# Kernel optimization log

Hardware: AMD Instinct MI355X
Metric: run time of the kernel (lower is better)

## Reference

```python
"""One inference step of a hybrid diffusion / flow-matching trunk (DEPTH layers) for two groups of requests sharing the same weights.

Layer pattern: even layers = RWKV-7 time mixing (head group A) and gated DeltaNet (head group B) as parallel head groups (one combined input projection, one output projection); odd layers = multi-scale pooling mixer. Every layer then has a SwiGLU FFN. Each sub-layer: RMSNorm -> adaLN (shift, scale) -> mixer -> gated residual. One final RMSNorm.

Inputs:
  x_prompt    (BATCH, SEQ, D_MODEL)           context tokens of new requests (modulated by c_ctx)
  x_sample    (DEC_BATCH, DEC_SEQ, D_MODEL)   noisy latent tokens, grid width GRID_W
  state_rwkv  (DEC_BATCH, N_AB, 2, H_A, HEAD_A, HEAD_A)   final context RWKV-7 states [fwd, bwd], (value, key) layout
  state_delta (DEC_BATCH, N_AB, 2, H_B, HEAD_B, HEAD_B)   final context gated-DeltaNet states [fwd, bwd], (key, value) layout
  c (DEC_BATCH, D_MODEL) conditioning, c_ctx (D_MODEL,) learned context modulation vector, then weights.
Outputs (tuple):
  y_prompt        (BATCH, SEQ, D_MODEL)
  y_sample        (DEC_BATCH, DEC_SEQ, D_MODEL)
  new_state_rwkv  (BATCH, N_AB, 2, H_A, HEAD_A, HEAD_A)
  new_state_delta (BATCH, N_AB, 2, H_B, HEAD_B, HEAD_B)
"""
import jax, jax.numpy as jnp
from jax import lax
import numpy as np

D_MODEL = 2048
BATCH = 16
SEQ = 256
DEPTH = 4
DEC_BATCH = 8
DEC_SEQ = 1024

GRID_W = 64
N_AB = (DEPTH + 1) // 2
N_POOL = DEPTH // 2
C_A = D_MODEL // 2
HEAD_A = 64
H_A = C_A // HEAD_A
DECAY_LORA = 64
ICLR_LORA = 64
GATE_LORA = 160
C_B = D_MODEL // 2
HEAD_B = 128
H_B = C_B // HEAD_B
CONV_W = 3
CHUNK = 64
C_PA = 3 * C_A + 2 * DECAY_LORA + 2 * ICLR_LORA + GATE_LORA
C_PB = 4 * C_B + 4 * H_B
C_IN = C_PA + C_PB
POOL_WINDOWS = (2, 4, 8, 16)
N_POOL_GROUPS = 4
C_G = D_MODEL // N_POOL_GROUPS
D_FF = ((8 * D_MODEL + 3 * 256 - 1) // (3 * 256)) * 256
RMS_EPS = 1e-6
GN_EPS = 64e-5


def _rmsnorm(x, w):
    xf = x.astype(jnp.float32)
    y = xf * lax.rsqrt(jnp.mean(xf * xf, -1, keepdims=True) + RMS_EPS)
    return (y * w.astype(jnp.float32)).astype(x.dtype)


def _l2norm(x, eps):
    return x * lax.rsqrt(jnp.sum(x * x, -1, keepdims=True) + eps)


def _from_prev(x, axis):
    pad = [(0, 0)] * x.ndim
    pad[axis] = (1, 0)
    return lax.slice_in_dim(jnp.pad(x, pad), 0, x.shape[axis], axis=axis)


def _from_next(x, axis):
    pad = [(0, 0)] * x.ndim
    pad[axis] = (0, 1)
    return lax.slice_in_dim(jnp.pad(x, pad), 1, x.shape[axis] + 1, axis=axis)


def _token_shift(p, grid):
    b, t, ch = p.shape
    if grid:
        rows = t // GRID_W
        p4 = p.reshape(b, rows, GRID_W, ch // 4, 4)
        s = jnp.stack([_from_prev(p4[..., 0], 2), _from_next(p4[..., 1], 2),
                       _from_prev(p4[..., 2], 1), _from_next(p4[..., 3], 1)], -1)
    else:
        p2 = p.reshape(b, t, ch // 2, 2)
        s = jnp.stack([_from_prev(p2[..., 0], 1), _from_next(p2[..., 1], 1)], -1)
    return s.reshape(b, t, ch)


def _centred_dwconv(x, w):
    t = x.shape[1]
    half = CONV_W // 2
    xp = jnp.pad(x, ((0, 0), (half, CONV_W - 1 - half), (0, 0)))
    return sum(xp[:, j:j + t] * w[j] for j in range(CONV_W))


def _groupnorm_heads(y, w, b):
    mu = jnp.mean(y, -1, keepdims=True)
    var = jnp.mean(jnp.square(y - mu), -1, keepdims=True)
    return (y - mu) * lax.rsqrt(var + GN_EPS) * w + b


def _rwkv7_scan(r, w, k, v, a, bb, s0, reverse):
    def step(S, inp):
        r_t, w_t, k_t, v_t, a_t, b_t = inp
        sa = jnp.einsum('bhvk,bhk->bhv', S, a_t)
        S = S * w_t[:, :, None, :] + sa[..., None] * b_t[:, :, None, :] + v_t[..., None] * k_t[:, :, None, :]
        return S, jnp.einsum('bhvk,bhk->bhv', S, r_t)
    xs = tuple(jnp.moveaxis(z, 1, 0) for z in (r, w, k, v, a, bb))
    S, ys = lax.scan(step, s0, xs, reverse=reverse)
    return jnp.moveaxis(ys, 0, 1), S


def _gdn_chunked(q, k, v, g, beta, s0):
    bn, t, h, dk = q.shape
    dv = v.shape[-1]
    n = t // CHUNK

    def blk(z):
        return jnp.moveaxis(z.reshape(bn, n, CHUNK, *z.shape[2:]), 3, 2)
    q = blk(q) * (dk ** -0.5)
    k = blk(k)
    v = blk(v)
    beta = blk(beta)
    g = jnp.cumsum(blk(g), axis=-1)
    idx = jnp.arange(CHUNK)
    incl = idx[:, None] >= idx[None, :]
    strict = idx[:, None] > idx[None, :]
    decay = jnp.exp(jnp.where(incl, g[..., :, None] - g[..., None, :], -jnp.inf))
    kb = k * beta[..., None]
    lmat = jnp.einsum('bnhik,bnhjk->bnhij', kb, k) * decay * strict
    amat = lmat + jnp.eye(CHUNK, dtype=lmat.dtype)
    rhs = jnp.concatenate([v * beta[..., None], kb * jnp.exp(g)[..., None]], -1)
    sol = lax.linalg.triangular_solve(amat, rhs, left_side=True, lower=True, unit_diagonal=True)
    u, wy = sol[..., :dv], sol[..., dv:]
    attn = jnp.einsum('bnhik,bnhjk->bnhij', q, k) * decay
    qg = q * jnp.exp(g)[..., None]
    g_last = g[..., -1]
    k_dec = k * jnp.exp(g_last[..., None] - g)[..., None]

    def step(S, inp):
        qg_c, w_c, u_c, attn_c, kd_c, gl_c = inp
        v_new = u_c - jnp.einsum('bhck,bhkv->bhcv', w_c, S)
        o = jnp.einsum('bhck,bhkv->bhcv', qg_c, S) + jnp.einsum('bhij,bhjv->bhiv', attn_c, v_new)
        S = S * jnp.exp(gl_c)[..., None, None] + jnp.einsum('bhck,bhcv->bhkv', kd_c, v_new)
        return S, o
    xs = tuple(jnp.moveaxis(z, 1, 0) for z in (qg, wy, u, attn, k_dec, g_last))
    S, o = lax.scan(step, s0, xs)
    o = jnp.transpose(o, (1, 0, 3, 2, 4)).reshape(bn, t, h, dv)
    return o, S


def _mixer_ab(h, grid, s_rwkv0, s_delta0, w_in, w_out, mu, w0, w2, a0, a2, g2, k_k, k_a, r_k,
              ln_w, ln_b, conv_w, a_log, dt_bias, gn_w):
    f32 = jnp.float32
    b, t, _ = h.shape
    p = h @ w_in
    pa = p[..., :C_PA]
    pa = (pa + (_token_shift(pa, grid) - pa) * mu).astype(f32)
    r, k, v, w_lo, a_lo, g_lo = jnp.split(
        pa, [C_A, 2 * C_A, 3 * C_A, 3 * C_A + 2 * DECAY_LORA, 3 * C_A + 2 * DECAY_LORA + 2 * ICLR_LORA], -1)
    w_lo = jnp.tanh(w_lo.reshape(b, t, 2, DECAY_LORA))
    a_lo = a_lo.reshape(b, t, 2, ICLR_LORA)
    w_log = -jax.nn.softplus(-(w0 + jnp.einsum('btdr,drc->btdc', w_lo, w2))) - 0.5
    decay = jnp.exp(-jnp.exp(w_log))
    iclr = jax.nn.sigmoid(a0 + jnp.einsum('btdr,drc->btdc', a_lo, a2))
    gate = jax.nn.sigmoid(g_lo) @ g2

    def heads(z):
        return z.reshape(b, t, H_A, HEAD_A)
    kk = _l2norm(heads(k * k_k), 1e-12)
    rh, vh = heads(r), heads(v)
    lnw, lnb = ln_w.reshape(H_A, HEAD_A), ln_b.reshape(H_A, HEAD_A)
    ys, fin_a = [], []
    for d in range(2):
        k_d = heads(k * (1 + (iclr[:, :, d] - 1) * k_a))
        y_d, s_d = _rwkv7_scan(rh, heads(decay[:, :, d]), k_d, vh, -kk, kk * heads(iclr[:, :, d]),
                               s_rwkv0[:, d].astype(f32), d == 1)
        ys.append(_groupnorm_heads(y_d, lnw, lnb) + jnp.sum(rh * k_d * r_k, -1, keepdims=True) * vh)
        fin_a.append(s_d)
    o_a = (ys[0] + ys[1]).reshape(b, t, C_A) * gate
    pb = p[..., C_PA:]
    qkv = jax.nn.silu(_centred_dwconv(pb[..., :3 * C_B], conv_w)).astype(f32)
    qd, kd, vd = jnp.split(qkv, 3, -1)
    qd = _l2norm(qd.reshape(b, t, H_B, HEAD_B), 1e-6)
    kd = _l2norm(kd.reshape(b, t, H_B, HEAD_B), 1e-6)
    vd = vd.reshape(b, t, H_B, HEAD_B)
    z = pb[..., 3 * C_B:4 * C_B].astype(f32).reshape(b, t, H_B, HEAD_B)
    beta = jax.nn.sigmoid(pb[..., 4 * C_B:4 * C_B + 2 * H_B].astype(f32)).reshape(b, t, 2, H_B)
    alpha = pb[..., 4 * C_B + 2 * H_B:].astype(f32).reshape(b, t, 2, H_B)
    g_log = -jnp.exp(a_log) * jax.nn.softplus(alpha + dt_bias)
    o_f, s_f = _gdn_chunked(qd, kd, vd, g_log[:, :, 0], beta[:, :, 0], s_delta0[:, 0].astype(f32))
    fl = lambda u_: jnp.flip(u_, 1)
    o_r, s_r = _gdn_chunked(fl(qd), fl(kd), fl(vd), fl(g_log[:, :, 1]), fl(beta[:, :, 1]),
                            s_delta0[:, 1].astype(f32))
    o_bd = o_f + fl(o_r)
    o_bd = o_bd * lax.rsqrt(jnp.mean(o_bd * o_bd, -1, keepdims=True) + RMS_EPS) * gn_w * jax.nn.silu(z)
    o_b = o_bd.reshape(b, t, C_B)
    out = jnp.concatenate([o_a, o_b], -1).astype(h.dtype) @ w_out
    return out, jnp.stack(fin_a, 1).astype(h.dtype), jnp.stack([s_f, s_r], 1).astype(h.dtype)


def _multiscale_pool(h, w_pool, scale):
    f32 = jnp.float32
    b, t, _ = h.shape
    hf = h.astype(f32)
    cs = jnp.pad(jnp.cumsum(hf, 1), ((0, 0), (1, 0), (0, 0)))
    pos = jnp.arange(t)
    means = []
    for gi, win in enumerate(POOL_WINDOWS):
        lo = jnp.clip(pos - win // 2, 0, t)
        hi = jnp.clip(pos - win // 2 + win, 0, t)
        cg = cs[..., gi * C_G:(gi + 1) * C_G]
        s = jnp.take(cg, hi, axis=1) - jnp.take(cg, lo, axis=1)
        means.append(s / (hi - lo).astype(f32)[:, None])
    p = jnp.stack(means, 2) - hf.reshape(b, t, N_POOL_GROUPS, C_G)
    y = jnp.einsum('btgc,gce->btge', p, w_pool).reshape(b, t, D_MODEL)
    return (y * scale).astype(h.dtype)


def _swiglu(h, wg, wu, wd):
    return (jax.nn.silu(h @ wg) * (h @ wu)) @ wd


def _trunk(x, cond, grid, s_rwkv0, s_delta0, shared, ab, pool, keep_state):
    mod_w, mod_b, norm_mix_w, norm_ffn_w, norm_final_w, w_gate, w_up, w_down = shared
    pool_w, pool_scale = pool
    cond_act = jax.nn.silu(cond)
    st_r, st_d = [], []
    for l in range(DEPTH):
        mod = (cond_act @ mod_w[l] + mod_b[l]).reshape(cond.shape[0], 1, 6, D_MODEL)
        shift_m, scale_m, gate_m, shift_f, scale_f, gate_f = (mod[:, :, j] for j in range(6))
        h = _rmsnorm(x, norm_mix_w[l]) * (1 + scale_m) + shift_m
        i = l // 2
        if l % 2 == 0:
            out, s_r, s_d = _mixer_ab(h, grid, s_rwkv0[:, i], s_delta0[:, i], *(prm[i] for prm in ab))
            if keep_state:
                st_r.append(s_r)
                st_d.append(s_d)
        else:
            out = _multiscale_pool(h, pool_w[i], pool_scale[i])
        x = x + gate_m * out
        h = _rmsnorm(x, norm_ffn_w[l]) * (1 + scale_f) + shift_f
        x = x + gate_f * _swiglu(h, w_gate[l], w_up[l], w_down[l])
    y = _rmsnorm(x, norm_final_w)
    if keep_state:
        return y, jnp.stack(st_r, 1), jnp.stack(st_d, 1)
    return y, None, None


def setup_inputs(seed: int = 0) -> dict:
    key = jax.random.key(seed)
    ks = iter(jax.random.split(key, 48))
    f32 = jnp.float32
    D = D_MODEL

    def nrm(shape, s):
        return jax.random.normal(next(ks), shape, f32) * s

    def uni(shape, lo, hi):
        return jax.random.uniform(next(ks), shape, f32, minval=lo, maxval=hi)

    dt = jnp.exp(uni((N_AB, 2, H_B), float(np.log(1e-3)), float(np.log(1e-1))))
    return {
        'x_prompt': nrm((BATCH, SEQ, D), 1.0),
        'x_sample': nrm((DEC_BATCH, DEC_SEQ, D), 1.0),
        'state_rwkv': nrm((DEC_BATCH, N_AB, 2, H_A, HEAD_A, HEAD_A), 1.0),
        'state_delta': nrm((DEC_BATCH, N_AB, 2, H_B, HEAD_B, HEAD_B), 0.3),
        'c': nrm((DEC_BATCH, D), 1.0),
        'c_ctx': nrm((D,), 1.0),
        'mod_w': nrm((DEPTH, D, 6 * D), 0.5 * D ** -0.5),
        'mod_b': nrm((DEPTH, 6 * D), 0.02),
        'norm_mix_w': 1.0 + nrm((DEPTH, D), 0.05),
        'norm_ffn_w': 1.0 + nrm((DEPTH, D), 0.05),
        'norm_final_w': 1.0 + nrm((D,), 0.05),
        'ab_w_in': nrm((N_AB, D, C_IN), D ** -0.5),
        'ab_w_out': nrm((N_AB, C_A + C_B, D), (C_A + C_B) ** -0.5),
        'rwkv_mu': uni((N_AB, C_PA), 0.0, 1.0),
        'rwkv_w0': uni((N_AB, 2, C_A), -6.0, -1.0),
        'rwkv_w2': nrm((N_AB, 2, DECAY_LORA, C_A), 0.1 * DECAY_LORA ** -0.5),
        'rwkv_a0': nrm((N_AB, 2, C_A), 0.1),
        'rwkv_a2': nrm((N_AB, 2, ICLR_LORA, C_A), 0.5 * ICLR_LORA ** -0.5),
        'rwkv_g2': nrm((N_AB, GATE_LORA, C_A), GATE_LORA ** -0.5),
        'rwkv_k_k': 0.85 + nrm((N_AB, C_A), 0.05),
        'rwkv_k_a': 1.0 + nrm((N_AB, C_A), 0.05),
        'rwkv_r_k': nrm((N_AB, H_A, HEAD_A), 0.1),
        'rwkv_ln_w': 1.0 + nrm((N_AB, C_A), 0.05),
        'rwkv_ln_b': nrm((N_AB, C_A), 0.01),
        'gdn_conv_w': nrm((N_AB, CONV_W, 3 * C_B), CONV_W ** -0.5),
        'gdn_a_log': jnp.log(uni((N_AB, 2, H_B), 1.0, 16.0)),
        'gdn_dt_bias': dt + jnp.log(-jnp.expm1(-dt)),
        'gdn_norm_w': 1.0 + nrm((N_AB, HEAD_B), 0.05),
        'pool_w': nrm((N_POOL, N_POOL_GROUPS, C_G, C_G), C_G ** -0.5),
        'pool_scale': 1.0 + nrm((N_POOL, D), 0.1),
        'ffn_w_gate': nrm((DEPTH, D, D_FF), D ** -0.5),
        'ffn_w_up': nrm((DEPTH, D, D_FF), D ** -0.5),
        'ffn_w_down': nrm((DEPTH, D_FF, D), D_FF ** -0.5),
    }


def reference(x_prompt, x_sample, state_rwkv, state_delta, c, c_ctx, mod_w, mod_b, norm_mix_w,
              norm_ffn_w, norm_final_w, ab_w_in, ab_w_out, rwkv_mu, rwkv_w0, rwkv_w2, rwkv_a0, rwkv_a2,
              rwkv_g2, rwkv_k_k, rwkv_k_a, rwkv_r_k, rwkv_ln_w, rwkv_ln_b, gdn_conv_w, gdn_a_log,
              gdn_dt_bias, gdn_norm_w, pool_w, pool_scale, ffn_w_gate, ffn_w_up, ffn_w_down):
    shared = (mod_w, mod_b, norm_mix_w, norm_ffn_w, norm_final_w, ffn_w_gate, ffn_w_up, ffn_w_down)
    ab = (ab_w_in, ab_w_out, rwkv_mu, rwkv_w0, rwkv_w2, rwkv_a0, rwkv_a2, rwkv_g2, rwkv_k_k, rwkv_k_a,
          rwkv_r_k, rwkv_ln_w, rwkv_ln_b, gdn_conv_w, gdn_a_log, gdn_dt_bias, gdn_norm_w)
    pool = (pool_w, pool_scale)
    bp = x_prompt.shape[0]
    zero_r = jnp.zeros((bp, N_AB, 2, H_A, HEAD_A, HEAD_A), x_prompt.dtype)
    zero_d = jnp.zeros((bp, N_AB, 2, H_B, HEAD_B, HEAD_B), x_prompt.dtype)
    y_prompt, new_state_rwkv, new_state_delta = _trunk(x_prompt, c_ctx[None, :], False, zero_r, zero_d,
                                                       shared, ab, pool, True)
    y_sample, _, _ = _trunk(x_sample, c, True, state_rwkv, state_delta, shared, ab, pool, False)
    return (y_prompt, y_sample, new_state_rwkv, new_state_delta)
```

## Files before the change

kernel.hip:

```cpp
#include <hip/hip_runtime.h>
#include <cstdio>
#include <cstdint>

namespace pg8 {
#define PG8_LAS __attribute__((address_space(3)))
typedef unsigned short bf16_t;
typedef short bf16x8 __attribute__((ext_vector_type(8)));
typedef float f32x4 __attribute__((ext_vector_type(4)));
typedef unsigned u32x4 __attribute__((ext_vector_type(4)));
constexpr int BM = 256, BK = 64, HALF = 128, HTB = HALF * BK * 2  , STAGE_BYTES = 8 * HTB, NXCD = 8, WGM = 8;

__host__ __device__ __forceinline__ int lds_byte(int r, int c) { const int st = (r >> 4) * 2 + (c >> 5), rr = r & 15, cc = c & 31, ob = rr * 64 + cc * 2; return st * 1024 + (ob ^ (((ob >> 9) & 1) << 5)); }
__host__ __device__ __forceinline__ void stage_rc(int b, int& R, int& C) { const int st = b / 1024, sb = b % 1024, swz = sb ^ (((sb >> 9) & 1) << 5); R = (st >> 1) * 16 + swz / 64; C = (st & 1) * 32 + (swz % 64) / 2; }
__host__ __device__ __forceinline__ int perm32(int rho) { const int n = rho >> 4, i = rho & 15; return 8 * (i >> 2) + 4 * n + (i & 3); }

struct Unit { int pm, pn; };
struct Gemm { const bf16_t* A; const bf16_t* Bt; int M, N, K, lda, ldb, gsh, gk; };

struct StaticOrder {
    int nM, nN, nwg, G, c;
    __host__ __device__ void init(int M, int N, int G_, int c_) { nM = M / BM; nN = N / BM; nwg = nM * nN; G = G_; c = c_; }
    __host__ __device__ bool next(int i, Unit& u) const {
        const long L = (long)i * G + c; if (L >= nwg) return false;
        int wgid = (int)L; { const int q = nwg / NXCD, r = nwg % NXCD, xcd = wgid % NXCD, off = wgid / NXCD; wgid = (xcd < r ? xcd * (q + 1) : r * (q + 1) + (xcd - r) * q) + off; }
        const int nig = WGM * nN, gid = wgid / nig, fm = gid * WGM, gsz = (nM - fm) < WGM ? (nM - fm) : WGM;
        u.pm = fm + ((wgid % nig) % gsz); u.pn = (wgid % nig) / gsz; return true;
    }
    __device__ __forceinline__ void a_ready(const Unit&) const {}
    __device__ __forceinline__ void done(const Unit&) const {}
};

__device__ __forceinline__ unsigned cvt_pk_bf16(float lo, float hi) { unsigned r; asm volatile("v_cvt_pk_bf16_f32 %0, %1, %2" : "=v"(r) : "v"(lo), "v"(hi)); return r; }

__device__ __forceinline__ int cond_of_panel(int pm) { return pm < 16 ? 0 : 1 + ((pm - 16) >> 2); }

struct EpiBf16 {
    static constexpr bool PERM = true, AFTER_DRAIN = false;
    bf16_t* O; int ldc;
    __device__ __forceinline__ void operator()(const f32x4 (&acc)[2][2][4][2], const Unit& u, int wr, int wc, int fr, int fq) const {
        const int row0 = u.pm * BM + wr * 64 + fr; const int col0 = u.pn * BM + wc * 32 + 8 * fq;
#pragma unroll
        for (int ai = 0; ai < 2; ++ai)
#pragma unroll
            for (int m = 0; m < 4; ++m) { bf16_t* rowp = O + (size_t)(row0 + ai * HALF + m * 16) * ldc + col0;
#pragma unroll
                for (int bj = 0; bj < 2; ++bj) { const f32x4 v0 = acc[ai][bj][m][0], v1 = acc[ai][bj][m][1];
                    u32x4 w; w.x = cvt_pk_bf16(v0[0], v0[1]); w.y = cvt_pk_bf16(v0[2], v0[3]); w.z = cvt_pk_bf16(v1[0], v1[1]); w.w = cvt_pk_bf16(v1[2], v1[3]);
                    *(u32x4*)(rowp + bj * HALF) = w; } }
    }
};
struct EpiSwiGLU {
    static constexpr bool PERM = true, AFTER_DRAIN = false;
    bf16_t* O; int ldc;
    __device__ __forceinline__ void operator()(const f32x4 (&acc)[2][2][4][2], const Unit& u, int wr, int wc, int fr, int fq) const {
        const int row0 = u.pm * BM + wr * 64 + fr; const int col0 = u.pn * HALF + wc * 32 + 8 * fq;
#pragma unroll
        for (int ai = 0; ai < 2; ++ai)
#pragma unroll
            for (int m = 0; m < 4; ++m) { bf16_t* rowp = O + (size_t)(row0 + ai * HALF + m * 16) * ldc + col0;
                float o[8];
#pragma unroll
                for (int n = 0; n < 2; ++n)
#pragma unroll
                    for (int e = 0; e < 4; ++e) { const float gte = acc[ai][0][m][n][e], up = acc[ai][1][m][n][e]; o[n * 4 + e] = gte * __builtin_amdgcn_rcpf(1.0f + __expf(-gte)) * up; }
                u32x4 w; w.x = cvt_pk_bf16(o[0], o[1]); w.y = cvt_pk_bf16(o[2], o[3]); w.z = cvt_pk_bf16(o[4], o[5]); w.w = cvt_pk_bf16(o[6], o[7]);
                *(u32x4*)rowp = w; }
    }
};
struct EpiResid {
    static constexpr bool PERM = false, AFTER_DRAIN = false;
    const float* xin_p; const float* xin_s; float* xout; const float* gate  ; const float* cscale;
    __device__ __forceinline__ void operator()(const f32x4 (&acc)[2][2][4][2], const Unit& u, int wr, int wc, int fr, int fq) const {
        const int row0 = u.pm * BM + wr * 64 + fr, col0 = u.pn * BM + wc * 32 + 4 * fq;
        const float* gp = gate + (size_t)cond_of_panel(u.pm) * 12288 + col0;
        f32x4 gv[2][2];
#pragma unroll
        for (int bj = 0; bj < 2; ++bj)
#pragma unroll
            for (int n = 0; n < 2; ++n) { gv[bj][n] = *(const f32x4*)(gp + bj * HALF + n * 16); if (cscale) gv[bj][n] = gv[bj][n] * *(const f32x4*)(cscale + col0 + bj * HALF + n * 16); }
#pragma unroll
        for (int ai = 0; ai < 2; ++ai)
#pragma unroll
            for (int m = 0; m < 4; ++m) { const int row = row0 + ai * HALF + m * 16;
                const float* xi = xin_p ? (row < 4096 ? xin_p + (size_t)row * 2048 : xin_s + (size_t)(row - 4096) * 2048) : xout + (size_t)row * 2048;
                float* xo = xout + (size_t)row * 2048;
#pragma unroll
                for (int bj = 0; bj < 2; ++bj)
#pragma unroll
                    for (int n = 0; n < 2; ++n) { const f32x4 xv = *(const f32x4*)(xi + col0 + bj * HALF + n * 16); *(f32x4*)(xo + col0 + bj * HALF + n * 16) = xv + gv[bj][n] * acc[ai][bj][m][n]; } }
    }
};

template <class Epi, class Sched, bool ALIGN_EPI = false, bool SP2 = false>
__device__ __forceinline__ void gemm_phase(PG8_LAS unsigned char* lds, const Gemm g, const Sched& S, const Epi& E) {
    const int tid = threadIdx.x, wid = __builtin_amdgcn_readfirstlane(tid >> 6), lane = tid & 63, wr = wid >> 2, wc = wid & 3, fr = lane & 15, fq = lane >> 4;
    const int K = g.K, nt = K / BK;
    unsigned voffA[2], voffB[2];
#pragma unroll
    for (int i = 0; i < 2; ++i) { int R, C; stage_rc(tid * 16 + i * 8192, R, C); const int Rb = Epi::PERM ? ((R & ~31) + perm32(R & 31)) : R;
        voffA[i] = (unsigned)(R * g.lda + C) * 2u; voffB[i] = (unsigned)(Rb * g.ldb + C) * 2u; }
    const size_t kstep = (size_t)(BK * 2);
    const size_t hstepA = (size_t)HALF * g.lda * 2, hstepB = (size_t)HALF * g.ldb * 2;
    const size_t tstepA = 2 * hstepA, tstepB = 2 * hstepB;
    const unsigned ldsw = (unsigned)wid * 1024u;
    const int aoff = lds_byte(wr * 64 + fr, fq * 8), boff = lds_byte(wc * 32 + fr, fq * 8);
#define PG8_SA(b, h) (((b) * 2 + (h)) * HTB)
#define PG8_SB(b, h) ((4 + (b) * 2 + (h)) * HTB)
#define PG8_STAGE(bufoff, gbase, voff) do { _Pragma("unroll") for (int _i = 0; _i < 2; ++_i) \
        __builtin_amdgcn_global_load_lds((const unsigned*)((const char*)(gbase) + (voff)[_i]), (PG8_LAS unsigned*)(lds + (bufoff) + ldsw + _i * 8192), 16, 0, 0); } while (0)
#define PG8_LDA(dst, b, h) do { _Pragma("unroll") for (int m = 0; m < 4; ++m) _Pragma("unroll") for (int k = 0; k < 2; ++k) dst[m][k] = *(const PG8_LAS bf16x8*)(lds + PG8_SA(b, h) + aoff + m * 2048 + k * 1024); } while (0)
#define PG8_LDB(dst, b, h) do { _Pragma("unroll") for (int n = 0; n < 2; ++n) _Pragma("unroll") for (int k = 0; k < 2; ++k) dst[n][k] = *(const PG8_LAS bf16x8*)(lds + PG8_SB(b, h) + boff + n * 2048 + k * 1024); } while (0)
#define PG8_MMA(ai, bj, At, Bt) do { __builtin_amdgcn_s_setprio(1); _Pragma("unroll") for (int m = 0; m < 4; ++m) _Pragma("unroll") for (int n = 0; n < 2; ++n) _Pragma("unroll") for (int k = 0; k < 2; ++k) \
        acc[ai][bj][m][n] = __builtin_amdgcn_mfma_f32_16x16x32_bf16(Bt[n][k], At[m][k], acc[ai][bj][m][n], 0, 0, 0); __builtin_amdgcn_s_setprio(0); } while (0)
#define PG8_WAIT_V(n) asm volatile("s_waitcnt vmcnt(" #n ")" ::: "memory")
#define PG8_WAIT_L(n) asm volatile("s_waitcnt lgkmcnt(" #n ")" ::: "memory")
#define PG8_BAR __builtin_amdgcn_s_barrier()
#define PG8_SCHED __builtin_amdgcn_sched_barrier(0)
    Unit cur, nxt; int ui = 0;
    if (!S.next(0, cur)) return;
    f32x4 acc[2][2][4][2];
#pragma unroll
    for (int a = 0; a < 2; ++a)
#pragma unroll
        for (int b = 0; b < 2; ++b)
#pragma unroll
            for (int m = 0; m < 4; ++m)
#pragma unroll
                for (int n = 0; n < 2; ++n) acc[a][b][m][n] = (f32x4){0.f, 0.f, 0.f, 0.f};
    bf16x8 At[4][2], B0[2][2], B1[2][2];
    const char* cA = (const char*)g.A + (size_t)cur.pm * tstepA + (size_t)((cur.pn >> g.gsh) * g.gk) * 2; const char* cB = (const char*)g.Bt + (size_t)cur.pn * tstepB;
    S.a_ready(cur);
    if constexpr (SP2) {
        PG8_STAGE(PG8_SB(0, 0), cB, voffB); PG8_STAGE(PG8_SB(0, 1), cB + hstepB, voffB); PG8_STAGE(PG8_SA(0, 0), cA, voffA); PG8_STAGE(PG8_SA(0, 1), cA + hstepA, voffA);
        if (wr == 1) PG8_BAR;
        PG8_WAIT_V(2); PG8_BAR;
        PG8_STAGE(PG8_SB(1, 0), cB + kstep, voffB); PG8_STAGE(PG8_SA(1, 0), cA + kstep, voffA); PG8_STAGE(PG8_SB(1, 1), cB + hstepB + kstep, voffB);
        PG8_WAIT_V(6); PG8_BAR;
    } else {
        PG8_STAGE(PG8_SB(0, 0), cB, voffB); PG8_STAGE(PG8_SA(0, 0), cA, voffA); PG8_STAGE(PG8_SB(0, 1), cB + hstepB, voffB); PG8_STAGE(PG8_SA(0, 1), cA + hstepA, voffA);
        if (wr == 1) PG8_BAR;
        PG8_WAIT_V(4); PG8_BAR;
        PG8_STAGE(PG8_SB(1, 0), cB + kstep, voffB); PG8_STAGE(PG8_SA(1, 0), cA + kstep, voffA); PG8_STAGE(PG8_SB(1, 1), cB + hstepB + kstep, voffB);
        PG8_WAIT_V(6); PG8_BAR;
    }
    for (;;) {
        const bool has_next = S.next(ui + 1, nxt);
        const char* nA = has_next ? (const char*)g.A + (size_t)nxt.pm * tstepA + (size_t)((nxt.pn >> g.gsh) * g.gk) * 2 : cA; const char* nB = has_next ? (const char*)g.Bt + (size_t)nxt.pn * tstepB : cB;
        for (int t = 0; t < nt; t += 2) {
            const bool last = (t == nt - 2);
            const char* a1 = cA + (size_t)(t + 1) * kstep;
            const char* a2 = last ? nA : cA + (size_t)(t + 2) * kstep; const char* b2 = last ? nB : cB + (size_t)(t + 2) * kstep;
            const char* a3 = a2 + kstep; const char* b3 = b2 + kstep;
            if (last && has_next) S.a_ready(nxt);
            if constexpr (SP2) {
            PG8_LDB(B0, 0, 0); PG8_LDB(B1, 0, 1); PG8_SCHED; PG8_LDA(At, 0, 0); PG8_STAGE(PG8_SA(1, 1), a1 + hstepA, voffA);
            PG8_WAIT_V(8); PG8_WAIT_L(0); PG8_BAR; PG8_MMA(0, 0, At, B0); PG8_MMA(0, 1, At, B1); PG8_BAR; PG8_SCHED;
            PG8_LDA(At, 0, 1); PG8_STAGE(PG8_SB(0, 0), b2, voffB); PG8_STAGE(PG8_SB(0, 1), b2 + hstepB, voffB); PG8_STAGE(PG8_SA(0, 0), a2, voffA);
            PG8_WAIT_V(8); PG8_WAIT_L(0); PG8_BAR; PG8_MMA(1, 0, At, B0); PG8_MMA(1, 1, At, B1); PG8_BAR; PG8_SCHED;
            PG8_LDB(B0, 1, 0); PG8_LDB(B1, 1, 1); PG8_SCHED; PG8_LDA(At, 1, 0); PG8_STAGE(PG8_SA(0, 1), a2 + hstepA, voffA);
            PG8_WAIT_V(8); PG8_WAIT_L(0); PG8_BAR; PG8_MMA(0, 0, At, B0); PG8_MMA(0, 1, At, B1); PG8_BAR; PG8_SCHED;
            PG8_LDA(At, 1, 1); PG8_STAGE(PG8_SB(1, 0), b3, voffB); PG8_STAGE(PG8_SB(1, 1), b3 + hstepB, voffB); PG8_STAGE(PG8_SA(1, 0), a3, voffA);
            PG8_WAIT_V(8); PG8_WAIT_L(0); PG8_BAR; PG8_MMA(1, 0, At, B0); PG8_MMA(1, 1, At, B1); PG8_BAR; PG8_SCHED;
            } else {
            PG8_LDB(B0, 0, 0); PG8_SCHED; PG8_LDA(At, 0, 0); PG8_STAGE(PG8_SA(1, 1), a1 + hstepA, voffA);
            PG8_WAIT_L(8); PG8_BAR; PG8_WAIT_L(0); PG8_MMA(0, 0, At, B0); PG8_BAR; PG8_SCHED;
            PG8_LDB(B1, 0, 1); PG8_STAGE(PG8_SB(0, 0), b2, voffB);
            PG8_BAR; PG8_WAIT_L(0); PG8_MMA(0, 1, At, B1); PG8_BAR;
            PG8_LDA(At, 0, 1); PG8_STAGE(PG8_SA(0, 0), a2, voffA);
            PG8_BAR; PG8_WAIT_L(0); PG8_MMA(1, 0, At, B0); PG8_BAR; PG8_SCHED;
            PG8_STAGE(PG8_SB(0, 1), b2 + hstepB, voffB);
            PG8_WAIT_V(6); PG8_BAR; PG8_MMA(1, 1, At, B1); PG8_BAR;
            PG8_LDB(B0, 1, 0); PG8_SCHED; PG8_LDA(At, 1, 0); PG8_STAGE(PG8_SA(0, 1), a2 + hstepA, voffA);
            PG8_WAIT_L(8); PG8_BAR; PG8_WAIT_L(0); PG8_MMA(0, 0, At, B0); PG8_BAR; PG8_SCHED;
            PG8_LDB(B1, 1, 1); PG8_STAGE(PG8_SB(1, 0), b3, voffB);
            PG8_BAR; PG8_WAIT_L(0); PG8_MMA(0, 1, At, B1); PG8_BAR;
            PG8_LDA(At, 1, 1); PG8_STAGE(PG8_SA(1, 0), a3, voffA);
            PG8_BAR; PG8_WAIT_L(0); PG8_MMA(1, 0, At, B0); PG8_BAR; PG8_SCHED;
            PG8_STAGE(PG8_SB(1, 1), b3 + hstepB, voffB);
            PG8_WAIT_V(6); PG8_BAR; PG8_MMA(1, 1, At, B1); PG8_BAR;
            }
        }
        if constexpr (ALIGN_EPI) { if (wr == 0) PG8_BAR; }
        if constexpr (!Epi::AFTER_DRAIN) { E(acc, cur, wr, wc, fr, fq); S.done(cur); }
        if (!has_next) break;
#pragma unroll
        for (int a = 0; a < 2; ++a)
#pragma unroll
            for (int b = 0; b < 2; ++b)
#pragma unroll
                for (int m = 0; m < 4; ++m)
#pragma unroll
                    for (int n = 0; n < 2; ++n) acc[a][b][m][n] = (f32x4){0.f, 0.f, 0.f, 0.f};
        cur = nxt; cA = nA; cB = nB; ++ui;
        if constexpr (ALIGN_EPI) { if (wr == 1) PG8_BAR; }
    }
    PG8_WAIT_V(0);
    if constexpr (!ALIGN_EPI) { if (wr == 0) PG8_BAR; }
    PG8_BAR;
    if constexpr (Epi::AFTER_DRAIN) { E.fused(acc, cur, wr, wc, fr, fq, lds, wid, lane); S.done(cur); }
#undef PG8_SA
#undef PG8_SB
#undef PG8_STAGE
#undef PG8_LDA
#undef PG8_LDB
#undef PG8_MMA
#undef PG8_WAIT_V
#undef PG8_WAIT_L
#undef PG8_BAR
#undef PG8_SCHED
}
}

constexpr int D = 2048, NTOK = 12288, NPROMPT = 4096, DFF = 5632, PW = 7680  , CPA = 3488;
constexpr int NWAVES = 8, NTHR = 512;
constexpr int PC_GDN = 3072, PC_Z = 6144, PC_LORA = 7168, PC_BETA = 7584, PC_ALPHA = 7600;
constexpr float RMS_EPS = 1e-6f, GN_EPS = 64e-5f;

constexpr size_t MiB = 1u << 20;
constexpr size_t WS_CTL = 0, CTL_ZERO_BYTES = 1 * MiB;
constexpr size_t WS_MOD = 1 * MiB;
constexpr size_t WS_WIN = 3 * MiB;
constexpr size_t WS_WOUT = 63 * MiB;
constexpr size_t WS_WGU = 79 * MiB;
constexpr size_t WS_WDN = 255 * MiB;
constexpr size_t WS_WPOOL = 343 * MiB;
constexpr size_t WS_H = 347 * MiB;
constexpr size_t WS_O = 395 * MiB;
constexpr size_t WS_P = 443 * MiB;
constexpr size_t WS_SC = 623 * MiB;
constexpr size_t SC_ONE = 48 * MiB;
constexpr size_t WS_Y = 1247 * MiB;
constexpr size_t WS_SMALL = 1439 * MiB;
constexpr size_t WS_LORA = 1443 * MiB;
constexpr size_t WS_END = 1445 * MiB;
constexpr int CW_BAR = 4096;

constexpr int LDS_STAGE = 131072, LDS_MISC = LDS_STAGE + 320, LDS_BYTES = 147456;

#define GAS __attribute__((address_space(1)))
#define LAS __attribute__((address_space(3)))
typedef unsigned short bf16;
typedef unsigned v4u __attribute__((ext_vector_type(4)));
typedef unsigned v2u __attribute__((ext_vector_type(2)));
typedef float f32x4 __attribute__((ext_vector_type(4)));
typedef float f32x2 __attribute__((ext_vector_type(2)));
#define LDS_WAIT() asm volatile("s_waitcnt lgkmcnt(0)" ::: "memory")

__device__ __forceinline__ unsigned f2bf(float f) { unsigned u = __builtin_bit_cast(unsigned, f); return (u + 0x7fffu + ((u >> 16) & 1u)) >> 16; }
__device__ __forceinline__ unsigned pk2(float lo, float hi) { return f2bf(lo) | (f2bf(hi) << 16); }
__device__ __forceinline__ float bf2f(bf16 b) { return __builtin_bit_cast(float, (unsigned)b << 16); }
__device__ __forceinline__ float bflo(unsigned w) { return __builtin_bit_cast(float, w << 16); }
__device__ __forceinline__ float bfhi(unsigned w) { return __builtin_bit_cast(float, w & 0xffff0000u); }
__device__ __forceinline__ float sigmoidf_(float x) { return 1.0f / (1.0f + __expf(-x)); }
__device__ __forceinline__ float siluf_(float x) { return x / (1.0f + __expf(-x)); }
__device__ __forceinline__ float softplusf_(float x) { return x > 20.f ? x : log1pf(__expf(x)); }
__device__ __forceinline__ float wave_sum(float v) {
#pragma unroll
    for (int o = 1; o < 64; o <<= 1) v += __shfl_xor(v, o);
    return v;
}
__device__ __forceinline__ int opaque_tid() { int t = threadIdx.x; asm volatile("" : "+v"(t)); return t; }
__device__ __forceinline__ float rdl(float v, int k) { return __builtin_bit_cast(float, __builtin_amdgcn_readlane(__builtin_bit_cast(int, v), k)); }

#define XB_TMO      128
#define XB_XCNT(j)  (256  + 64 * (j))
#define XB_XSUB(j)  (1280 + 64 * (j))
#define XB_XGEN(j)  (2304 + 64 * (j))
#define XB_TOP      3328
#define XB_TOPGEN   3392
#define XCD_BAR_WORDS 3456
#define XB_SPIN_CAP (1u << 18)
__device__ __forceinline__ unsigned xb_ld(unsigned* p)              { return __hip_atomic_load(p, __ATOMIC_RELAXED, __HIP_MEMORY_SCOPE_AGENT); }
__device__ __forceinline__ unsigned xb_add(unsigned* p, unsigned v) { return __hip_atomic_fetch_add(p, v, __ATOMIC_RELAXED, __HIP_MEMORY_SCOPE_AGENT); }
__device__ __forceinline__ unsigned xb_xcc_id() { return (unsigned)__builtin_amdgcn_s_getreg((3 << 11) | 20) & 0xFu; }
#define XB_SPIN(cond, bar) do { unsigned _sp = 0; while (cond) { __builtin_amdgcn_s_sleep(1); \
    if ((++_sp & 255u) == 0u) { if (xb_ld(&(bar)[XB_TMO])) break; if (_sp > XB_SPIN_CAP) { atomicAdd(&(bar)[XB_TMO], 1u); break; } } } } while (0)
struct XcdBarrier { unsigned* bar; unsigned x; volatile LAS unsigned* st; };
__device__ __forceinline__ XcdBarrier xcd_barrier_post(unsigned* bar, volatile LAS unsigned* st) {
    XcdBarrier b; b.bar = bar; b.x = xb_xcc_id(); b.st = st;
    if (threadIdx.x == 0) (void)xb_add(&bar[XB_XCNT(b.x)], 1u);
    return b;
}
__device__ __forceinline__ void xcd_barrier_complete(unsigned* bar, unsigned x, unsigned& nloc, unsigned& nx) {
    const unsigned G = gridDim.x * gridDim.y * gridDim.z;
    unsigned sum, cnt, mine, sp = 0u;
    for (;;) {
        sum = 0u; cnt = 0u; mine = 0u;
#pragma unroll
        for (unsigned j = 0; j < 16; ++j) { const unsigned c = xb_ld(&bar[XB_XCNT(j)]); sum += c; cnt += (c > 0u) ? 1u : 0u; mine = (j == x) ? c : mine; }
        if (sum == G) break;
        __builtin_amdgcn_s_sleep(1);
        if ((++sp & 255u) == 0u) { if (xb_ld(&bar[XB_TMO])) break; if (sp > XB_SPIN_CAP) { atomicAdd(&bar[XB_TMO], 1u); break; } }
    }
    nloc = mine > 0u ? mine : 1u; nx = cnt > 0u ? cnt : 1u;
}
__device__ __forceinline__ void xcd_barrier(const XcdBarrier& b) {
    asm volatile("s_waitcnt vmcnt(0)" ::: "memory");
    __syncthreads();
    if (threadIdx.x == 0) {
        unsigned* bar = b.bar;
        __builtin_amdgcn_s_waitcnt(0);
        unsigned nloc = b.st[0], nx = b.st[1];
        if (nloc == 0u) { xcd_barrier_complete(bar, b.x, nloc, nx); b.st[0] = nloc; b.st[1] = nx; }
        const unsigned old = xb_add(&bar[XB_XSUB(b.x)], 1u);
        const unsigned gen = old / nloc;
        if (old + 1u == (gen + 1u) * nloc) {
            __builtin_amdgcn_fence(__ATOMIC_RELEASE, "agent");
            asm volatile("s_waitcnt vmcnt(0)" ::: "memory");
            const unsigned og = xb_add(&bar[XB_TOP], 1u);
            const unsigned tg = og / nx;
            if (og + 1u == (tg + 1u) * nx) xb_add(&bar[XB_TOPGEN], 1u);
            else XB_SPIN(xb_ld(&bar[XB_TOPGEN]) == tg, bar);
            __builtin_amdgcn_fence(__ATOMIC_ACQUIRE, "agent");
            xb_add(&bar[XB_XGEN(b.x)], 1u);
            asm volatile("s_waitcnt vmcnt(0)" ::: "memory");
        } else {
            XB_SPIN(xb_ld(&bar[XB_XGEN(b.x)]) == gen, bar);
            __builtin_amdgcn_fence(__ATOMIC_ACQUIRE, "agent");
            asm volatile("s_waitcnt vmcnt(0)" ::: "memory");
        }
    }
    __syncthreads();
}

enum { I_XP = 0, I_XS, I_SRW, I_SDL, I_C, I_CCTX, I_MODW, I_MODB, I_NMIX, I_NFFN, I_NFIN, I_WIN, I_WOUT, I_MU, I_W0, I_W2, I_A0, I_A2, I_G2, I_KK, I_KA, I_RK, I_LNW, I_LNB,
       I_CONVW, I_ALOG, I_DTB, I_GNW, I_POOLW, I_POOLS, I_WG, I_WU, I_WD, N_IN };
struct Args { const float* in[N_IN]; float* out; unsigned char* ws; int ph_lo, ph_hi; };
constexpr size_t OUT_SRW = (size_t)NTOK * D, OUT_SDL = OUT_SRW + (size_t)16 * 2 * 2 * 16 * 64 * 64;

__device__ __forceinline__ void conv_item(const float* W, int K, int N, bf16* WT, int drow0, LAS float* scr, int kb, int nb, int lane) {
    const int k0 = 64 * kb, n0 = 32 * nb;
#pragma unroll 8
    for (int i = 0; i < 32; ++i) { const int kk = 2 * i + (lane >> 5); scr[kk * 33 + (lane & 31)] = W[(size_t)(k0 + kk) * N + n0 + (lane & 31)]; }
    LDS_WAIT(); asm volatile("" ::: "memory");
    const int c = lane & 7;
#pragma unroll
    for (int j = 0; j < 4; ++j) { const int n = (lane >> 3) + 8 * j; const LAS float* s = scr + (8 * c) * 33 + n;
        v4u o; o.x = pk2(s[0 * 33], s[1 * 33]); o.y = pk2(s[2 * 33], s[3 * 33]); o.z = pk2(s[4 * 33], s[5 * 33]); o.w = pk2(s[6 * 33], s[7 * 33]);
        *(v4u*)(WT + (size_t)(drow0 + n) * K + k0 + 8 * c) = o; }
    LDS_WAIT(); asm volatile("" ::: "memory");
}
__device__ __forceinline__ int win_row(int n) { return n < 3072 ? n : (n < CPA ? PC_LORA + (n - 3072) : (n < CPA + 4096 ? PC_GDN + (n - CPA) : n)); }

__device__ __forceinline__ void ph_pre(const Args& a, LAS unsigned char* lds) {
    const int tid = opaque_tid(), lane = tid & 63, wave = __builtin_amdgcn_readfirstlane(tid >> 6);
    const int G = gridDim.x;
    LAS float* ca = (LAS float*)lds;
    LAS float* red = (LAS float*)(lds + 2048 * 9 * 4);
    for (int i = tid; i < 9 * 2048; i += NTHR) { const int c = i / 2048, k = i - c * 2048; const float v = c == 0 ? a.in[I_CCTX][k] : a.in[I_C][(c - 1) * 2048 + k]; ca[k * 9 + c] = siluf_(v); }
    __syncthreads();
    float* MOD = (float*)(a.ws + WS_MOD);
    for (int task = blockIdx.x; task < 4 * 96; task += G) {
        const int l = task / 96, cb = task - l * 96;
        const float* wp = a.in[I_MODW] + ((size_t)l * 2048 + wave * 256) * 12288 + cb * 128 + lane * 2;
        float acc[9][2];
#pragma unroll
        for (int c = 0; c < 9; ++c) { acc[c][0] = 0.f; acc[c][1] = 0.f; }
        for (int k8 = 0; k8 < 256; k8 += 8) {
            f32x2 wv[8];
#pragma unroll
            for (int j = 0; j < 8; ++j) wv[j] = *(const f32x2*)(wp + (size_t)(k8 + j) * 12288);
#pragma unroll
            for (int j = 0; j < 8; ++j) { const LAS float* cp = ca + (wave * 256 + k8 + j) * 9;
#pragma unroll
                for (int c = 0; c < 9; ++c) { const float s = cp[c]; acc[c][0] += s * wv[j].x; acc[c][1] += s * wv[j].y; } }
        }
#pragma unroll
        for (int c = 0; c < 9; ++c) { red[(wave * 18 + c * 2) * 64 + lane] = acc[c][0]; red[(wave * 18 + c * 2 + 1) * 64 + lane] = acc[c][1]; }
        __syncthreads();
        for (int o = tid; o < 9 * 128; o += NTHR) { const int c = o >> 7, col = o & 127, ln = col >> 1, j = col & 1; float s = a.in[I_MODB][l * 12288 + cb * 128 + col];
#pragma unroll
            for (int w = 0; w < 8; ++w) s += red[(w * 18 + c * 2 + j) * 64 + ln];
            MOD[((size_t)l * 9 + c) * 12288 + cb * 128 + col] = s; }
        __syncthreads();
    }
    __syncthreads();
    LAS float* scr = (LAS float*)(lds + wave * 16384);
    const int gw = blockIdx.x * NWAVES + wave, NGW = G * NWAVES;
    bf16* WIN = (bf16*)(a.ws + WS_WIN); bf16* WOUT = (bf16*)(a.ws + WS_WOUT); bf16* WGU = (bf16*)(a.ws + WS_WGU); bf16* WDN = (bf16*)(a.ws + WS_WDN); bf16* WPOOL = (bf16*)(a.ws + WS_WPOOL);
    constexpr int IT_WIN = 32 * 238, IT_WOUT = 32 * 64, IT_GU = 32 * 176, IT_DN = 88 * 64, IT_POOL = 8 * 16;
    constexpr int NITEMS = 2 * IT_WIN + 2 * IT_WOUT + 8 * IT_GU + 4 * IT_DN + 8 * IT_POOL;
    for (int it = gw; it < NITEMS; it += NGW) {
        int r = it;
        if (r < 2 * IT_WIN) { const int i = r / IT_WIN; r -= i * IT_WIN; const int kb = r / 238, nb = r - kb * 238;
            conv_item(a.in[I_WIN] + (size_t)i * 2048 * 7616, 2048, 7616, WIN + (size_t)i * PW * 2048, win_row(32 * nb), scr, kb, nb, lane); continue; } r -= 2 * IT_WIN;
        if (r < 2 * IT_WOUT) { const int i = r / IT_WOUT; r -= i * IT_WOUT; const int kb = r / 64, nb = r - kb * 64;
            conv_item(a.in[I_WOUT] + (size_t)i * 2048 * 2048, 2048, 2048, WOUT + (size_t)i * 2048 * 2048, 32 * nb, scr, kb, nb, lane); continue; } r -= 2 * IT_WOUT;
        if (r < 8 * IT_GU) { const int li = r / IT_GU; r -= li * IT_GU; const int l = li >> 1, up = li & 1; const int kb = r / 176, nb = r - kb * 176; const int n0 = 32 * nb;
            conv_item(a.in[up ? I_WU : I_WG] + (size_t)l * 2048 * DFF, 2048, DFF, WGU + (size_t)l * 11264 * 2048, (n0 >> 7) * 256 + up * 128 + (n0 & 127), scr, kb, nb, lane); continue; } r -= 8 * IT_GU;
        if (r < 4 * IT_DN) { const int l = r / IT_DN; r -= l * IT_DN; const int kb = r / 64, nb = r - kb * 64;
            conv_item(a.in[I_WD] + (size_t)l * DFF * 2048, DFF, 2048, WDN + (size_t)l * 2048 * DFF, 32 * nb, scr, kb, nb, lane); continue; } r -= 4 * IT_DN;
        { const int ig = r / IT_POOL; r -= ig * IT_POOL; const int kb = r / 16, nb = r - kb * 16;
            conv_item(a.in[I_POOLW] + (size_t)ig * 512 * 512, 512, 512, WPOOL + (size_t)ig * 512 * 512, 32 * nb, scr, kb, nb, lane); }
    }
    { bf16* LW = (bf16*)(a.ws + WS_LORA); const int gt = blockIdx.x * NTHR + tid, NGT = G * NTHR;
        for (int idx = gt; idx < 8 * 65536; idx += NGT) { const int mat = idx >> 16, n = (idx >> 6) & 1023, k = idx & 63;
            const float v = (mat < 4 ? a.in[I_W2] : a.in[I_A2])[((size_t)(mat & 3) * 64 + k) * 1024 + n]; LW[idx] = (bf16)f2bf(v); }
        for (int idx = gt; idx < 2 * 1024 * 160; idx += NGT) { const int i2 = idx / (1024 * 160), r = idx - i2 * 1024 * 160, n = r / 160, k = r - n * 160;
            LW[8 * 65536 + idx] = (bf16)f2bf(a.in[I_G2][((size_t)i2 * 160 + k) * 1024 + n]); } }
    for (int r = gw; r < 128; r += NGW) { bf16* row = WIN + ((size_t)(r >> 6) * PW + 7616 + (r & 63)) * 2048; const v4u z = {0u, 0u, 0u, 0u};
#pragma unroll
        for (int j = 0; j < 4; ++j) *(v4u*)(row + (j * 64 + lane) * 8) = z; }
}

__device__ __forceinline__ void ph_norm(const Args& a, int l, int which) {
    const int tid = opaque_tid(), lane = tid & 63, wave = __builtin_amdgcn_readfirstlane(tid >> 6);
    const int gw = blockIdx.x * NWAVES + wave, NGW = gridDim.x * NWAVES;
    const float* nw = a.in[which ? I_NFFN : I_NMIX] + l * 2048;
    const float* MOD = (const float*)(a.ws + WS_MOD) + (size_t)l * 9 * 12288;
    bf16* H = (bf16*)(a.ws + WS_H);
    const bool from_in = (l == 0 && which == 0);
    for (int m = gw; m < NTOK; m += NGW) {
        const float* xr = from_in ? (m < NPROMPT ? a.in[I_XP] + (size_t)m * D : a.in[I_XS] + (size_t)(m - NPROMPT) * D) : a.out + (size_t)m * D;
        const int cond = m < NPROMPT ? 0 : 1 + ((m - NPROMPT) >> 10);
        const float* sh = MOD + (size_t)cond * 12288 + (which ? 3 : 0) * 2048; const float* sc = sh + 2048;
        f32x4 v[8]; float s = 0.f;
#pragma unroll
        for (int j = 0; j < 8; ++j) { v[j] = *(const f32x4*)(xr + 4 * lane + 256 * j); s += (v[j].x * v[j].x + v[j].y * v[j].y) + (v[j].z * v[j].z + v[j].w * v[j].w); }
        const float rstd = 1.0f / sqrtf(wave_sum(s) * (1.0f / D) + RMS_EPS);
#pragma unroll
        for (int j = 0; j < 8; ++j) { const int c = 4 * lane + 256 * j; const f32x4 w = *(const f32x4*)(nw + c), s1 = *(const f32x4*)(sc + c), s0 = *(const f32x4*)(sh + c);
            const f32x4 y = (v[j] * rstd) * w * (s1 + 1.0f) + s0;
            v2u o; o.x = pk2(y.x, y.y); o.y = pk2(y.z, y.w); *(v2u*)(H + (size_t)m * D + c) = o; }
    }
}
__device__ __forceinline__ void ph_final(const Args& a) {
    const int tid = opaque_tid(), lane = tid & 63, wave = __builtin_amdgcn_readfirstlane(tid >> 6);
    const int gw = blockIdx.x * NWAVES + wave, NGW = gridDim.x * NWAVES;
    const float* nw = a.in[I_NFIN];
    for (int m = gw; m < NTOK; m += NGW) {
        float* xr = a.out + (size_t)m * D;
        f32x4 v[8]; float s = 0.f;
#pragma unroll
        for (int j = 0; j < 8; ++j) { v[j] = *(const f32x4*)(xr + 4 * lane + 256 * j); s += (v[j].x * v[j].x + v[j].y * v[j].y) + (v[j].z * v[j].z + v[j].w * v[j].w); }
        const float rstd = 1.0f / sqrtf(wave_sum(s) * (1.0f / D) + RMS_EPS);
#pragma unroll
        for (int j = 0; j < 8; ++j) { const int c = 4 * lane + 256 * j; const f32x4 w = *(const f32x4*)(nw + c); *(f32x4*)(xr + c) = (v[j] * rstd) * w; }
    }
}
__device__ __forceinline__ void ph_pool(const Args& a) {
    const int tid = opaque_tid(), lane = tid & 63, wave = __builtin_amdgcn_readfirstlane(tid >> 6);
    const int gw = blockIdx.x * NWAVES + wave, NGW = gridDim.x * NWAVES;
    const bf16* H = (const bf16*)(a.ws + WS_H); bf16* O = (bf16*)(a.ws + WS_O);
    for (int m = gw; m < NTOK; m += NGW) {
        const bool samp = m >= NPROMPT; const int T = samp ? 1024 : 256; const int base = samp ? NPROMPT + (((m - NPROMPT) >> 10) << 10) : (m >> 8) << 8; const int t = m - base;
#pragma unroll
        for (int g = 0; g < 4; ++g) {
            const int win = 2 << g; int lo = t - win / 2, hi = lo + win; lo = lo < 0 ? 0 : lo; hi = hi > T ? T : hi;
            const int c = g * 512 + lane * 8;
            float s[8];
#pragma unroll
            for (int e = 0; e < 8; ++e) s[e] = 0.f;
            for (int r = lo; r < hi; ++r) { const v4u w = *(const v4u*)(H + (size_t)(base + r) * D + c);
                s[0] += bflo(w.x); s[1] += bfhi(w.x); s[2] += bflo(w.y); s[3] += bfhi(w.y); s[4] += bflo(w.z); s[5] += bfhi(w.z); s[6] += bflo(w.w); s[7] += bfhi(w.w); }
            const float inv = 1.0f / (float)(hi - lo);
            const v4u w = *(const v4u*)(H + (size_t)m * D + c);
            v4u o; o.x = pk2(s[0] * inv - bflo(w.x), s[1] * inv - bfhi(w.x)); o.y = pk2(s[2] * inv - bflo(w.y), s[3] * inv - bfhi(w.y));
            o.z = pk2(s[4] * inv - bflo(w.z), s[5] * inv - bfhi(w.z)); o.w = pk2(s[6] * inv - bflo(w.w), s[7] * inv - bfhi(w.w));
            *(v4u*)(O + (size_t)m * D + c) = o;
        }
    }
}

typedef short sfrag __attribute__((ext_vector_type(8)));
union Frag { sfrag v; unsigned u[4]; };
typedef __bf16 bf16x2_t __attribute__((ext_vector_type(2)));
__device__ __forceinline__ unsigned cvtpk(float lo, float hi) { const f32x2 v = {lo, hi}; return __builtin_bit_cast(unsigned, __builtin_convertvector(v, bf16x2_t)); }
__device__ __forceinline__ f32x4 mma(const Frag& A, const Frag& B, f32x4 C) { return __builtin_amdgcn_mfma_f32_16x16x32_bf16(A.v, B.v, C, 0, 0, 0); }
__device__ __forceinline__ Frag feed1(f32x4 d0) { Frag f; f.u[0] = cvtpk(d0.x, d0.y); f.u[1] = cvtpk(d0.z, d0.w); f.u[2] = 0u; f.u[3] = 0u; return f; }
__device__ __forceinline__ Frag feed2(f32x4 d0, f32x4 d1) { Frag f; f.u[0] = cvtpk(d0.x, d0.y); f.u[1] = cvtpk(d0.z, d0.w); f.u[2] = cvtpk(d1.x, d1.y); f.u[3] = cvtpk(d1.z, d1.w); return f; }
#define DPP_SHR(x, n, fill) __builtin_bit_cast(float, __builtin_amdgcn_update_dpp(__builtin_bit_cast(int, (float)(fill)), __builtin_bit_cast(int, (float)(x)), 0x110 + (n), 0xf, 0xf, false))
__device__ __forceinline__ float row_scan16(float x) { x += DPP_SHR(x, 1, 0.f); x += DPP_SHR(x, 2, 0.f); x += DPP_SHR(x, 4, 0.f); x += DPP_SHR(x, 8, 0.f); return x; }
__device__ __forceinline__ float lane_get(float x, int src) { return __builtin_bit_cast(float, __builtin_amdgcn_ds_bpermute(src << 2, __builtin_bit_cast(int, x))); }
constexpr f32x4 F4Z = {0.f, 0.f, 0.f, 0.f};
__device__ __forceinline__ f32x4 tri_inv_T(f32x4 dL, f32x4 dLT, f32x4 eye) {
    const Frag fL = feed1(dL), fLT = feed1(dLT);
    const f32x4 L2 = mma(fLT, fL, F4Z), L2T = mma(fL, fLT, F4Z);
    const Frag f2 = feed1(L2), f2T = feed1(L2T);
    const f32x4 L4 = mma(f2T, f2, F4Z), L4T = mma(f2, f2T, F4Z);
    const f32x4 L8 = mma(feed1(L4T), feed1(L4), F4Z);
    const f32x4 R1 = mma(feed1(L2 + eye), feed1(dLT + eye), F4Z);
    const f32x4 R2 = mma(feed1(L4 + eye), feed1(R1), F4Z);
    return mma(feed1(L8 + eye), feed1(R2), F4Z);
}

__device__ __forceinline__ void rwkv_task(const Args& a, int i, int s, int h, int d, int lane, LAS float* wscr) {
    constexpr size_t S1 = (size_t)NTOK * 1024;
    const bf16* SCb = (const bf16*)(a.ws + WS_SC);
    const bf16 *Rb = SCb, *Ab = SCb + S1, *Vb = SCb + 2 * S1, *Kb = SCb + (3 + d) * S1, *Bb = SCb + (5 + d) * S1, *LWb = SCb + (7 + d) * S1;
    float* Y = (float*)(a.ws + WS_Y) + d * S1;
    const int T = s < 16 ? 256 : 1024; const int row0 = s < 16 ? s * 256 : NPROMPT + (s - 16) * 1024;
    const int c = lane & 15, q = lane >> 4;
    f32x4 S[4][4];
    if (s >= 16) { const float* s0 = a.in[I_SRW] + ((((size_t)(s - 16) * 2 + i) * 2 + d) * 16 + h) * 4096;
#pragma unroll
        for (int kt = 0; kt < 4; ++kt)
#pragma unroll
            for (int vt = 0; vt < 4; ++vt) S[kt][vt] = *(const f32x4*)(s0 + (16 * vt + c) * 64 + 16 * kt + 4 * q); }
    else {
#pragma unroll
        for (int kt = 0; kt < 4; ++kt)
#pragma unroll
            for (int vt = 0; vt < 4; ++vt) S[kt][vt] = F4Z; }
    Frag sel[2];
#pragma unroll
    for (int p = 0; p < 2; ++p)
#pragma unroll
        for (int j = 0; j < 4; ++j) { const int e0 = 2 * j - 4 * p; const bool on = ((lane >> 2) & 3) == q && (e0 == (lane & 3) || e0 + 1 == (lane & 3)) && (j >> 1) == p;
            sel[p].u[j] = on ? (((lane & 1) == 0) ? 0x00003F80u : 0x3F800000u) : 0u; }
    bool mlt[4], mle[4]; f32x4 eye;
#pragma unroll
    for (int n = 0; n < 4; ++n) { mlt[n] = (4 * q + n) < c; mle[n] = (4 * q + n) <= c; eye[n] = (4 * q + n) == c ? 1.f : 0.f; }
    const int nch = T >> 4;
    const size_t hoff = (size_t)h * 64 + 4 * q;
    v2u nr[4], na[4], nk[4], nb[4], nlw[4], nv[4];
    for (int ch = 0; ch < nch; ++ch) {
        { const int tok = d ? T - 1 - (16 * ch + c) : 16 * ch + c; const size_t o = (size_t)(row0 + tok) * 1024 + hoff;
#pragma unroll
            for (int g = 0; g < 4; ++g) { nr[g] = *(const v2u*)(Rb + o + 16 * g); na[g] = *(const v2u*)(Ab + o + 16 * g); nk[g] = *(const v2u*)(Kb + o + 16 * g); nb[g] = *(const v2u*)(Bb + o + 16 * g); nlw[g] = *(const v2u*)(LWb + o + 16 * g); nv[g] = *(const v2u*)(Vb + o + 16 * g); } }
        Frag f_at[2], f_rt[2], f_bt[2], f_kt[2], f_bh[2], f_kh[2], f_v[2];
#pragma unroll
        for (int g = 0; g < 4; ++g) {
            const int ks = g >> 1, hf = g & 1;
            float lw_[4] = {bflo(nlw[g].x), bfhi(nlw[g].x), bflo(nlw[g].y), bfhi(nlw[g].y)};
            float r_[4] = {bflo(nr[g].x), bfhi(nr[g].x), bflo(nr[g].y), bfhi(nr[g].y)}, a_[4] = {bflo(na[g].x), bfhi(na[g].x), bflo(na[g].y), bfhi(na[g].y)};
            float k_[4] = {bflo(nk[g].x), bfhi(nk[g].x), bflo(nk[g].y), bfhi(nk[g].y)}, b_[4] = {bflo(nb[g].x), bfhi(nb[g].x), bflo(nb[g].y), bfhi(nb[g].y)};
            float at[4], rt[4], bt[4], kt[4], bh[4], kh[4];
#pragma unroll
            for (int n = 0; n < 4; ++n) {
                const float G = row_scan16(lw_[n]); const float E1 = __builtin_amdgcn_exp2f(G), E2 = __builtin_amdgcn_rcpf(E1); const float E3 = DPP_SHR(E1, 1, 1.0f);
                const float ec = lane_get(E1, (lane & 48) | 15); wscr[(g * 4 + n) * 64 + lane] = ec;
                at[n] = a_[n] * E3; rt[n] = r_[n] * E1; bt[n] = b_[n] * E2; kt[n] = k_[n] * E2; bh[n] = bt[n] * ec; kh[n] = kt[n] * ec;
            }
            f_at[ks].u[2 * hf] = cvtpk(at[0], at[1]); f_at[ks].u[2 * hf + 1] = cvtpk(at[2], at[3]); f_rt[ks].u[2 * hf] = cvtpk(rt[0], rt[1]); f_rt[ks].u[2 * hf + 1] = cvtpk(rt[2], rt[3]);
            f_bt[ks].u[2 * hf] = cvtpk(bt[0], bt[1]); f_bt[ks].u[2 * hf + 1] = cvtpk(bt[2], bt[3]); f_kt[ks].u[2 * hf] = cvtpk(kt[0], kt[1]); f_kt[ks].u[2 * hf + 1] = cvtpk(kt[2], kt[3]);
            f_bh[ks].u[2 * hf] = cvtpk(bh[0], bh[1]); f_bh[ks].u[2 * hf + 1] = cvtpk(bh[2], bh[3]); f_kh[ks].u[2 * hf] = cvtpk(kh[0], kh[1]); f_kh[ks].u[2 * hf + 1] = cvtpk(kh[2], kh[3]);
            f_v[ks].u[2 * hf] = nv[g].x; f_v[ks].u[2 * hf + 1] = nv[g].y;
            __builtin_amdgcn_sched_barrier(0);
        }
        v2u pV[4]; LAS v4u* sBK = (LAS v4u*)(wscr + 1024);
#pragma unroll
        for (int g = 0; g < 4; ++g) { const f32x4 dv = mma(f_v[g >> 1], sel[g & 1], F4Z); pV[g].x = cvtpk(dv.x, dv.y); pV[g].y = cvtpk(dv.z, dv.w);
            const Frag fb = feed2(mma(f_bh[g >> 1], sel[g & 1], F4Z), mma(f_kh[g >> 1], sel[g & 1], F4Z)); sBK[g * 64 + lane] = (v4u){fb.u[0], fb.u[1], fb.u[2], fb.u[3]}; }
        __builtin_amdgcn_sched_barrier(0);
        f32x4 dLab = mma(f_at[1], f_bt[1], mma(f_at[0], f_bt[0], F4Z));
        f32x4 dLabT = mma(f_bt[1], f_at[1], mma(f_bt[0], f_at[0], F4Z));
        f32x4 dLakT = mma(f_kt[1], f_at[1], mma(f_kt[0], f_at[0], F4Z));
        f32x4 dArbT = mma(f_bt[1], f_rt[1], mma(f_bt[0], f_rt[0], F4Z));
        f32x4 dArkT = mma(f_kt[1], f_rt[1], mma(f_kt[0], f_rt[0], F4Z));
#pragma unroll
        for (int n = 0; n < 4; ++n) { dLab[n] = (c < 4 * q + n) ? dLab[n] : 0.f; dLabT[n] = mlt[n] ? dLabT[n] : 0.f; dLakT[n] = mlt[n] ? dLakT[n] : 0.f; dArbT[n] = mle[n] ? dArbT[n] : 0.f; dArkT[n] = mle[n] ? dArkT[n] : 0.f; }
        const Frag fTT = feed1(tri_inv_T(dLab, dLabT, eye)), fLakT = feed1(dLakT), fArbT = feed1(dArbT), fArkT = feed1(dArkT);
        __builtin_amdgcn_sched_barrier(0);
        v2u pSA[4];
        const int tokbase = 16 * ch + 4 * q;
#pragma unroll
        for (int vt = 0; vt < 4; ++vt) {
            const Frag fS0 = feed2(S[0][vt], S[1][vt]), fS1 = feed2(S[2][vt], S[3][vt]); Frag fV; fV.u[0] = pV[vt].x; fV.u[1] = pV[vt].y; fV.u[2] = 0u; fV.u[3] = 0u;
            f32x4 rhs = mma(f_at[1], fS1, mma(f_at[0], fS0, F4Z)); rhs = mma(fLakT, fV, rhs);
            const f32x4 sa = mma(fTT, feed1(rhs), F4Z); pSA[vt].x = cvtpk(sa.x, sa.y); pSA[vt].y = cvtpk(sa.z, sa.w);
            Frag fSA; fSA.u[0] = pSA[vt].x; fSA.u[1] = pSA[vt].y; fSA.u[2] = 0u; fSA.u[3] = 0u;
            f32x4 y = mma(f_rt[1], fS1, mma(f_rt[0], fS0, F4Z)); y = mma(fArbT, fSA, y); y = mma(fArkT, fV, y);
#pragma unroll
            for (int n = 0; n < 4; ++n) { const int t = tokbase + n; const int tok = d ? T - 1 - t : t; Y[(size_t)(row0 + tok) * 1024 + h * 64 + 16 * vt + c] = y[n]; }
            __builtin_amdgcn_sched_barrier(0);
        }
#pragma unroll
        for (int vt = 0; vt < 4; ++vt) { Frag fB; fB.u[0] = pSA[vt].x; fB.u[1] = pSA[vt].y; fB.u[2] = pV[vt].x; fB.u[3] = pV[vt].y;
#pragma unroll
            for (int kt = 0; kt < 4; ++kt) { f32x4 cin;
#pragma unroll
                for (int n = 0; n < 4; ++n) cin[n] = S[kt][vt][n] * wscr[(kt * 4 + n) * 64 + lane];
                const v4u w = sBK[kt * 64 + lane]; Frag fbk; fbk.u[0] = w.x; fbk.u[1] = w.y; fbk.u[2] = w.z; fbk.u[3] = w.w;
                S[kt][vt] = mma(fbk, fB, cin); } }
    }
    if (s < 16) { float* so = a.out + OUT_SRW + ((((size_t)s * 2 + i) * 2 + d) * 16 + h) * 4096;
#pragma unroll
        for (int kt = 0; kt < 4; ++kt)
#pragma unroll
            for (int vt = 0; vt < 4; ++vt) *(f32x4*)(so + (16 * vt + c) * 64 + 16 * kt + 4 * q) = S[kt][vt]; }
}

__device__ __forceinline__ Frag scale_frag(const Frag& x, float sc) { Frag f;
#pragma unroll
    for (int j = 0; j < 4; ++j) f.u[j] = cvtpk(bflo(x.u[j]) * sc, bfhi(x.u[j]) * sc);
    return f; }
__device__ __forceinline__ void gdn_task(const Args& a, int i, int s, int h, int d, int vb, int lane, LAS float* wscr) {
    constexpr size_t S1 = (size_t)NTOK * 1024;
    const bf16* SCb = (const bf16*)(a.ws + WS_SC);
    const bf16 *Qb = SCb + 9 * S1, *KDb = SCb + 10 * S1, *VDb = SCb + 11 * S1;
    const float* BETA = (const float*)(a.ws + WS_SMALL) + (size_t)NTOK * 32; const float* GG = BETA + (size_t)NTOK * 16;
    float* O = (float*)(a.ws + WS_Y) + 2 * S1 + d * S1;
    const int T = s < 16 ? 256 : 1024; const int row0 = s < 16 ? s * 256 : NPROMPT + (s - 16) * 1024;
    const int c = lane & 15, q = lane >> 4;
    f32x4 S[8][2];
    if (s >= 16) { const float* s0 = a.in[I_SDL] + ((((size_t)(s - 16) * 2 + i) * 2 + d) * 8 + h) * 16384 + 32 * vb + c;
#pragma unroll
        for (int kt = 0; kt < 8; ++kt)
#pragma unroll
            for (int vt = 0; vt < 2; ++vt)
#pragma unroll
                for (int n = 0; n < 4; ++n) S[kt][vt][n] = s0[(16 * kt + 4 * q + n) * 128 + 16 * vt]; }
    else {
#pragma unroll
        for (int kt = 0; kt < 8; ++kt) { S[kt][0] = F4Z; S[kt][1] = F4Z; } }
    Frag sel[2];
#pragma unroll
    for (int p = 0; p < 2; ++p)
#pragma unroll
        for (int j = 0; j < 4; ++j) { const int e0 = 2 * j - 4 * p; const bool on = ((lane >> 2) & 3) == q && (e0 == (lane & 3) || e0 + 1 == (lane & 3)) && (j >> 1) == p;
            sel[p].u[j] = on ? (((lane & 1) == 0) ? 0x00003F80u : 0x3F800000u) : 0u; }
    f32x4 eye;
#pragma unroll
    for (int n = 0; n < 4; ++n) eye[n] = (4 * q + n) == c ? 1.f : 0.f;
    const int nch = T >> 4;
    Frag nk[4], nq[4], nv; float nbeta, ng;
    { const int tok = d ? T - 1 - c : c; const size_t row = row0 + tok; const size_t o = row * 1024 + h * 128 + 4 * q;
#pragma unroll
        for (int ks = 0; ks < 4; ++ks) { const v2u k0 = *(const v2u*)(KDb + o + 32 * ks), k1 = *(const v2u*)(KDb + o + 32 * ks + 16), q0 = *(const v2u*)(Qb + o + 32 * ks), q1 = *(const v2u*)(Qb + o + 32 * ks + 16);
            nk[ks].u[0] = k0.x; nk[ks].u[1] = k0.y; nk[ks].u[2] = k1.x; nk[ks].u[3] = k1.y; nq[ks].u[0] = q0.x; nq[ks].u[1] = q0.y; nq[ks].u[2] = q1.x; nq[ks].u[3] = q1.y; }
        { const v2u v0 = *(const v2u*)(VDb + o + 32 * vb), v1 = *(const v2u*)(VDb + o + 32 * vb + 16); nv.u[0] = v0.x; nv.u[1] = v0.y; nv.u[2] = v1.x; nv.u[3] = v1.y; }
        nbeta = BETA[row * 16 + d * 8 + h]; ng = GG[row * 16 + d * 8 + h]; }
    for (int ch = 0; ch < nch; ++ch) {
        const float beta = nbeta, gl = ng;
        const float G = row_scan16(gl); const float GC = lane_get(G, (lane & 48) | 15);
        float Grow[4], Brow[4];
#pragma unroll
        for (int n = 0; n < 4; ++n) { Grow[n] = lane_get(G, (lane & 48) | (4 * q + n)); Brow[n] = lane_get(beta, (lane & 48) | (4 * q + n)); }
        const float eG = __builtin_amdgcn_exp2f(G), eGCG = __builtin_amdgcn_exp2f(GC - G), eGC = __builtin_amdgcn_exp2f(GC);
        f32x4 dKK = F4Z, dKQ = F4Z;
#pragma unroll
        for (int ks = 0; ks < 4; ++ks) { dKK = mma(nk[ks], nk[ks], dKK); dKQ = mma(nk[ks], nq[ks], dKQ); }
        f32x4 dL, dLT, dAtT;
#pragma unroll
        for (int n = 0; n < 4; ++n) { const int r = 4 * q + n;
            const float eij = __builtin_amdgcn_exp2f(fminf(Grow[n] - G, 0.f)), eji = __builtin_amdgcn_exp2f(fminf(G - Grow[n], 0.f));
            dL[n] = (c < r) ? -Brow[n] * dKK[n] * eij : 0.f;
            dLT[n] = (r < c) ? -beta * dKK[n] * eji : 0.f;
            dAtT[n] = (r <= c) ? dKQ[n] * eji * 0.08838834764831845f : 0.f; }
        const Frag fTT = feed1(tri_inv_T(dL, dLT, eye)), fAtT = feed1(dAtT);
        f32x4 dV[2]; dV[0] = mma(nv, sel[0], F4Z); dV[1] = mma(nv, sel[1], F4Z);
        LAS v2u* sKd = (LAS v2u*)wscr;
#pragma unroll
        for (int ks = 0; ks < 4; ++ks) { const Frag kd = scale_frag(nk[ks], eGCG); const f32x4 t0 = mma(kd, sel[0], F4Z), t1 = mma(kd, sel[1], F4Z);
            sKd[(2 * ks) * 64 + lane] = (v2u){cvtpk(t0.x, t0.y), cvtpk(t0.z, t0.w)}; sKd[(2 * ks + 1) * 64 + lane] = (v2u){cvtpk(t1.x, t1.y), cvtpk(t1.z, t1.w)}; }
        Frag fX[4], fQg[4];
#pragma unroll
        for (int ks = 0; ks < 4; ++ks) { fX[ks] = scale_frag(nk[ks], beta * eG); fQg[ks] = scale_frag(nq[ks], eG * 0.08838834764831845f); }
        const int tokbase = 16 * ch + 4 * q;
#pragma unroll
        for (int vt = 0; vt < 2; ++vt) {
            f32x4 M = F4Z, o = F4Z;
#pragma unroll
            for (int ks = 0; ks < 4; ++ks) { const Frag fS = feed2(S[2 * ks][vt], S[2 * ks + 1][vt]); M = mma(fX[ks], fS, M); o = mma(fQg[ks], fS, o); }
            f32x4 rhs;
#pragma unroll
            for (int n = 0; n < 4; ++n) rhs[n] = Brow[n] * dV[vt][n] - M[n];
            const Frag fVn = feed1(mma(fTT, feed1(rhs), F4Z));
            o = mma(fAtT, fVn, o);
#pragma unroll
            for (int n = 0; n < 4; ++n) { const int t = tokbase + n; const int tok = d ? T - 1 - t : t; O[(size_t)(row0 + tok) * 1024 + h * 128 + 32 * vb + 16 * vt + c] = o[n]; }
#pragma unroll
            for (int kt = 0; kt < 8; ++kt) { const v2u w = sKd[kt * 64 + lane]; Frag fK; fK.u[0] = w.x; fK.u[1] = w.y; fK.u[2] = 0u; fK.u[3] = 0u; S[kt][vt] = mma(fK, fVn, S[kt][vt] * eGC); }
        }
        asm volatile("" ::: "memory");
        { const int chn = ch + 1 < nch ? ch + 1 : ch; const int tok = d ? T - 1 - (16 * chn + c) : 16 * chn + c; const size_t row = row0 + tok; const size_t o = row * 1024 + h * 128 + 4 * q;
#pragma unroll
            for (int ks = 0; ks < 4; ++ks) { const v2u k0 = *(const v2u*)(KDb + o + 32 * ks), k1 = *(const v2u*)(KDb + o + 32 * ks + 16), q0 = *(const v2u*)(Qb + o + 32 * ks), q1 = *(const v2u*)(Qb + o + 32 * ks + 16);
                nk[ks].u[0] = k0.x; nk[ks].u[1] = k0.y; nk[ks].u[2] = k1.x; nk[ks].u[3] = k1.y; nq[ks].u[0] = q0.x; nq[ks].u[1] = q0.y; nq[ks].u[2] = q1.x; nq[ks].u[3] = q1.y; }
            { const v2u v0 = *(const v2u*)(VDb + o + 32 * vb), v1 = *(const v2u*)(VDb + o + 32 * vb + 16); nv.u[0] = v0.x; nv.u[1] = v0.y; nv.u[2] = v1.x; nv.u[3] = v1.y; }
            nbeta = BETA[row * 16 + d * 8 + h]; ng = GG[row * 16 + d * 8 + h]; }
    }
    if (s < 16) { float* so = a.out + OUT_SDL + ((((size_t)s * 2 + i) * 2 + d) * 8 + h) * 16384 + 32 * vb + c;
#pragma unroll
        for (int kt = 0; kt < 8; ++kt)
#pragma unroll
            for (int vt = 0; vt < 2; ++vt)
#pragma unroll
                for (int n = 0; n < 4; ++n) so[(16 * kt + 4 * q + n) * 128 + 16 * vt] = S[kt][vt][n]; }
}
__device__ __forceinline__ void ph_scan(const Args& a, LAS unsigned char* lds, int i) {
    const int tid = opaque_tid(), lane = tid & 63, wave = __builtin_amdgcn_readfirstlane(tid >> 6);
    LAS float* wscr = (LAS float*)(lds + wave * 8192);
    const int G = gridDim.x;
    for (int task = wave * G + blockIdx.x; task < 2304; task += NWAVES * G) {
        if (task >= 256 && task < 512) { const int t = task - 256; rwkv_task(a, i, 16 + (t >> 5), (t & 31) >> 1, t & 1, lane, wscr); }
        else if (task >= 1024 && task < 1536) { const int t = task - 1024; rwkv_task(a, i, t >> 5, (t & 31) >> 1, t & 1, lane, wscr); }
    }
    asm volatile("" ::: "memory");
    for (int task = wave * G + blockIdx.x; task < 2304; task += NWAVES * G) {
        if (task < 256 || task >= 1536) { const int t = task < 256 ? task : task - 1536 + 256; const int s = t >> 6, r = t & 63; gdn_task(a, i, s, r >> 3, (r >> 2) & 1, r & 3, lane, wscr); }
        else if (task >= 512 && task < 1024) { const int t = task - 512; const int s = 16 + (t >> 6), r = t & 63; gdn_task(a, i, s, r >> 3, (r >> 2) & 1, r & 3, lane, wscr); }
    }
}
__device__ __forceinline__ void tok_info(int m, bool& samp, int& T, int& t) { samp = m >= NPROMPT; T = samp ? 1024 : 256; t = samp ? ((m - NPROMPT) & 1023) : (m & 255); }
__device__ __forceinline__ void shift_nb(bool samp, int T, int t, int n, int& dt, bool& valid) {
    if (!samp) { if (n & 1) { dt = 1; valid = t + 1 < T; } else { dt = -1; valid = t > 0; } }
    else { const int col = t & 63, row = t >> 6;
        if (n == 0) { dt = -1; valid = col > 0; } else if (n == 1) { dt = 1; valid = col < 63; } else if (n == 2) { dt = -64; valid = row > 0; } else { dt = 64; valid = row < 15; } }
}
constexpr int LA_LD = 424;
__device__ __forceinline__ void ph_prep(const Args& a, LAS unsigned char* lds, int i) {
    const int tid = opaque_tid(), lane = tid & 63, wave = __builtin_amdgcn_readfirstlane(tid >> 6);
    const int c = lane & 15, q = lane >> 4;
    const bf16* P = (const bf16*)(a.ws + WS_P);
    bf16* SC = (bf16*)(a.ws + WS_SC); constexpr size_t S1 = (size_t)NTOK * 1024;
    bf16 *Rb = SC, *Ab = SC + S1, *Vb = SC + 2 * S1, *Kb = SC + 3 * S1, *Bb = SC + 5 * S1, *Wb = SC + 7 * S1, *Qb = SC + 9 * S1, *KDb = SC + 10 * S1, *VDb = SC + 11 * S1;
    float* GT = (float*)(SC + 12 * S1);
    float* BON = (float*)(a.ws + WS_SMALL); float* BETA = BON + (size_t)NTOK * 32; float* GG = BETA + (size_t)NTOK * 16;
    const float* MU = a.in[I_MU] + i * CPA;
    const bf16* W2T = (const bf16*)(a.ws + WS_LORA) + (size_t)i * 2 * 1024 * 64;
    const bf16* A2T = (const bf16*)(a.ws + WS_LORA) + (size_t)4 * 1024 * 64 + (size_t)i * 2 * 1024 * 64;
    const bf16* G2T = (const bf16*)(a.ws + WS_LORA) + (size_t)8 * 1024 * 64 + (size_t)i * 1024 * 160;
    LAS bf16* la = (LAS bf16*)lds;
    for (int tile = blockIdx.x; tile < NTOK / 48; tile += gridDim.x) {
        const int m0 = tile * 48;
        for (int idx = tid; idx < 48 * 416; idx += NTHR) {
            const int tt = idx / 416, jj = idx - tt * 416; const int m = m0 + tt; bool samp; int T, t; tok_info(m, samp, T, t);
            int dt; bool valid; shift_nb(samp, T, t, jj & 3, dt, valid);
            const float x = bf2f(P[(size_t)m * PW + PC_LORA + jj]); const float xs = valid ? bf2f(P[(size_t)(m + dt) * PW + PC_LORA + jj]) : 0.f;
            float v = x + (xs - x) * MU[3072 + jj];
            if (jj < 128) v = tanhf(v); else if (jj >= 256) v = sigmoidf_(v);
            la[tt * LA_LD + jj] = (bf16)f2bf(v);
        }
        __syncthreads();
#pragma unroll 1
        for (int u = 0; u < 6; ++u) {
            const int hd = wave * 2 + u / 3, mt = u % 3; const int m = m0 + 16 * mt + c; bool samp; int T, t; tok_info(m, samp, T, t);
            int dtn[4]; bool vn[4];
#pragma unroll
            for (int n = 0; n < 4; ++n) shift_nb(samp, T, t, n, dtn[n], vn[n]);
            float ss = 0.f;
#pragma unroll 1
            for (int nt = 0; nt < 4; ++nt) { const int ch = hd * 64 + 16 * nt + 4 * q; const bf16* pk = P + (size_t)m * PW + 1024 + ch;
                const v2u wk = *(const v2u*)pk; const f32x4 muk = *(const f32x4*)(MU + 1024 + ch), kkw = *(const f32x4*)(a.in[I_KK] + i * 1024 + ch);
                const float xk[4] = {bflo(wk.x), bfhi(wk.x), bflo(wk.y), bfhi(wk.y)};
#pragma unroll
                for (int n = 0; n < 4; ++n) { const float nk = vn[n] ? bf2f(pk[(long)dtn[n] * PW + n]) : 0.f; const float kkr = (xk[n] + (nk - xk[n]) * muk[n]) * kkw[n]; ss += kkr * kkr; } }
            ss += __shfl_xor(ss, 16); ss += __shfl_xor(ss, 32);
            const float kn = 1.0f / sqrtf(ss + 1e-12f);
            float bon0 = 0.f, bon1 = 0.f;
            const LAS bf16* lrow = la + (16 * mt + c) * LA_LD + 8 * q;
#pragma unroll 1
            for (int nt = 0; nt < 4; ++nt) {
                f32x4 wl0 = F4Z, wl1 = F4Z, al0 = F4Z, al1 = F4Z, gl = F4Z;
#pragma unroll
                for (int ks = 0; ks < 2; ++ks) {
                    const size_t wo = ((size_t)hd * 64 + 16 * nt + c) * 64 + 32 * ks + 8 * q;
                    Frag b, w; v4u x;
                    x = *(const LAS v4u*)(lrow + 32 * ks); b.u[0] = x.x; b.u[1] = x.y; b.u[2] = x.z; b.u[3] = x.w; x = *(const v4u*)(W2T + wo); w.u[0] = x.x; w.u[1] = x.y; w.u[2] = x.z; w.u[3] = x.w; wl0 = mma(w, b, wl0);
                    x = *(const LAS v4u*)(lrow + 64 + 32 * ks); b.u[0] = x.x; b.u[1] = x.y; b.u[2] = x.z; b.u[3] = x.w; x = *(const v4u*)(W2T + 65536 + wo); w.u[0] = x.x; w.u[1] = x.y; w.u[2] = x.z; w.u[3] = x.w; wl1 = mma(w, b, wl1);
                    x = *(const LAS v4u*)(lrow + 128 + 32 * ks); b.u[0] = x.x; b.u[1] = x.y; b.u[2] = x.z; b.u[3] = x.w; x = *(const v4u*)(A2T + wo); w.u[0] = x.x; w.u[1] = x.y; w.u[2] = x.z; w.u[3] = x.w; al0 = mma(w, b, al0);
                    x = *(const LAS v4u*)(lrow + 192 + 32 * ks); b.u[0] = x.x; b.u[1] = x.y; b.u[2] = x.z; b.u[3] = x.w; x = *(const v4u*)(A2T + 65536 + wo); w.u[0] = x.x; w.u[1] = x.y; w.u[2] = x.z; w.u[3] = x.w; al1 = mma(w, b, al1);
                }
#pragma unroll
                for (int ks = 0; ks < 5; ++ks) { Frag b, w; v4u x = *(const LAS v4u*)(lrow + 256 + 32 * ks); b.u[0] = x.x; b.u[1] = x.y; b.u[2] = x.z; b.u[3] = x.w;
                    x = *(const v4u*)(G2T + ((size_t)hd * 64 + 16 * nt + c) * 160 + 32 * ks + 8 * q); w.u[0] = x.x; w.u[1] = x.y; w.u[2] = x.z; w.u[3] = x.w; gl = mma(w, b, gl); }
                const int ch = hd * 64 + 16 * nt + 4 * q; const size_t o = (size_t)m * 1024 + ch; const bf16* pr = P + (size_t)m * PW + ch;
                const v2u wr = *(const v2u*)pr, wk = *(const v2u*)(pr + 1024), wv = *(const v2u*)(pr + 2048);
                const f32x4 mur = *(const f32x4*)(MU + ch), muk = *(const f32x4*)(MU + 1024 + ch), muv = *(const f32x4*)(MU + 2048 + ch);
                const f32x4 kkw = *(const f32x4*)(a.in[I_KK] + i * 1024 + ch), kaw = *(const f32x4*)(a.in[I_KA] + i * 1024 + ch), rkw = *(const f32x4*)(a.in[I_RK] + i * 1024 + ch);
                const f32x4 w00 = *(const f32x4*)(a.in[I_W0] + (i * 2 + 0) * 1024 + ch), w01 = *(const f32x4*)(a.in[I_W0] + (i * 2 + 1) * 1024 + ch);
                const f32x4 a00 = *(const f32x4*)(a.in[I_A0] + (i * 2 + 0) * 1024 + ch), a01 = *(const f32x4*)(a.in[I_A0] + (i * 2 + 1) * 1024 + ch);
                const float xr[4] = {bflo(wr.x), bfhi(wr.x), bflo(wr.y), bfhi(wr.y)}, xk[4] = {bflo(wk.x), bfhi(wk.x), bflo(wk.y), bfhi(wk.y)}, xv[4] = {bflo(wv.x), bfhi(wv.x), bflo(wv.y), bfhi(wv.y)};
                float r_[4], v_[4], kk[4], lw0[4], lw1[4], kd0[4], kd1[4], b0[4], b1[4];
#pragma unroll
                for (int n = 0; n < 4; ++n) { const bf16* pn = pr + (long)dtn[n] * PW + n;
                    const float nr = vn[n] ? bf2f(pn[0]) : 0.f, nk = vn[n] ? bf2f(pn[1024]) : 0.f, nv = vn[n] ? bf2f(pn[2048]) : 0.f;
                    r_[n] = xr[n] + (nr - xr[n]) * mur[n]; const float k_ = xk[n] + (nk - xk[n]) * muk[n]; v_[n] = xv[n] + (nv - xv[n]) * muv[n];
                    kk[n] = k_ * kkw[n] * kn;
                    const float ic0 = sigmoidf_(a00[n] + al0[n]), ic1 = sigmoidf_(a01[n] + al1[n]);
                    lw0[n] = -0.6065306597f * 1.4426950409f * sigmoidf_(w00[n] + wl0[n]); lw1[n] = -0.6065306597f * 1.4426950409f * sigmoidf_(w01[n] + wl1[n]);
                    kd0[n] = k_ * (1.0f + (ic0 - 1.0f) * kaw[n]); kd1[n] = k_ * (1.0f + (ic1 - 1.0f) * kaw[n]); b0[n] = kk[n] * ic0; b1[n] = kk[n] * ic1;
                    bon0 += r_[n] * kd0[n] * rkw[n]; bon1 += r_[n] * kd1[n] * rkw[n]; }
                *(v2u*)(Rb + o) = (v2u){cvtpk(r_[0], r_[1]), cvtpk(r_[2], r_[3])}; *(v2u*)(Vb + o) = (v2u){cvtpk(v_[0], v_[1]), cvtpk(v_[2], v_[3])};
                *(v2u*)(Ab + o) = (v2u){cvtpk(-kk[0], -kk[1]), cvtpk(-kk[2], -kk[3])};
                *(v2u*)(Kb + o) = (v2u){cvtpk(kd0[0], kd0[1]), cvtpk(kd0[2], kd0[3])}; *(v2u*)(Kb + S1 + o) = (v2u){cvtpk(kd1[0], kd1[1]), cvtpk(kd1[2], kd1[3])};
                *(v2u*)(Bb + o) = (v2u){cvtpk(b0[0], b0[1]), cvtpk(b0[2], b0[3])}; *(v2u*)(Bb + S1 + o) = (v2u){cvtpk(b1[0], b1[1]), cvtpk(b1[2], b1[3])};
                *(v2u*)(Wb + o) = (v2u){cvtpk(lw0[0], lw0[1]), cvtpk(lw0[2], lw0[3])}; *(v2u*)(Wb + S1 + o) = (v2u){cvtpk(lw1[0], lw1[1]), cvtpk(lw1[2], lw1[3])};
                *(f32x4*)(GT + o) = gl;
            }
            bon0 += __shfl_xor(bon0, 16); bon0 += __shfl_xor(bon0, 32); bon1 += __shfl_xor(bon1, 16); bon1 += __shfl_xor(bon1, 32);
            if (q == 0) { BON[((size_t)m * 2 + 0) * 16 + hd] = bon0; BON[((size_t)m * 2 + 1) * 16 + hd] = bon1; }
        }
#pragma unroll 1
        for (int r3 = 0; r3 < 3; ++r3) {
            const int unit = wave + 8 * r3; const int hd = unit / 3, mt = unit - hd * 3; const int m = m0 + 16 * mt + c; bool samp; int T, t; tok_info(m, samp, T, t);
            const bool hp = t > 0, hn = t + 1 < T; const float* cw = a.in[I_CONVW] + (size_t)i * 3 * 3072;
            float sqk[2] = {0.f, 0.f};
#pragma unroll
            for (int pass = 0; pass < 2; ++pass) {
                float scl[2] = {1.f, 1.f};
                if (pass == 1) { sqk[0] += __shfl_xor(sqk[0], 16); sqk[0] += __shfl_xor(sqk[0], 32); sqk[1] += __shfl_xor(sqk[1], 16); sqk[1] += __shfl_xor(sqk[1], 32);
                    scl[0] = 1.0f / sqrtf(sqk[0] + 1e-6f); scl[1] = 1.0f / sqrtf(sqk[1] + 1e-6f); }
#pragma unroll
                for (int part = 0; part < 3; ++part) {
                    if (pass == 0 && part == 2) continue;
                    bf16* dst = part == 0 ? Qb : (part == 1 ? KDb : VDb); const float sc = part < 2 ? scl[part] : 1.f; float acc = 0.f;
#pragma unroll 2
                    for (int g = 0; g < 8; ++g) { const int ch = part * 1024 + hd * 128 + 16 * g + 4 * q; const bf16* pp = P + (size_t)m * PW + PC_GDN + ch;
                        const v2u x1 = *(const v2u*)pp; v2u x0 = {0u, 0u}, x2 = {0u, 0u}; if (hp) x0 = *(const v2u*)(pp - PW); if (hn) x2 = *(const v2u*)(pp + PW);
                        const f32x4 c0 = *(const f32x4*)(cw + ch), c1 = *(const f32x4*)(cw + 3072 + ch), c2 = *(const f32x4*)(cw + 2 * 3072 + ch);
                        float val[4];
                        val[0] = siluf_(bflo(x0.x) * c0[0] + bflo(x1.x) * c1[0] + bflo(x2.x) * c2[0]); val[1] = siluf_(bfhi(x0.x) * c0[1] + bfhi(x1.x) * c1[1] + bfhi(x2.x) * c2[1]);
                        val[2] = siluf_(bflo(x0.y) * c0[2] + bflo(x1.y) * c1[2] + bflo(x2.y) * c2[2]); val[3] = siluf_(bfhi(x0.y) * c0[3] + bfhi(x1.y) * c1[3] + bfhi(x2.y) * c2[3]);
                        if (pass == 0) acc += (val[0] * val[0] + val[1] * val[1]) + (val[2] * val[2] + val[3] * val[3]);
                        else *(v2u*)(dst + (size_t)m * 1024 + hd * 128 + 16 * g + 4 * q) = (v2u){cvtpk(val[0] * sc, val[1] * sc), cvtpk(val[2] * sc, val[3] * sc)}; }
                    if (pass == 0) sqk[part] = acc;
                }
            }
        }
        for (int idx = tid; idx < 48 * 16; idx += NTHR) { const int tt = idx >> 4, dh = idx & 15; const int m = m0 + tt;
            BETA[(size_t)m * 16 + dh] = sigmoidf_(bf2f(P[(size_t)m * PW + PC_BETA + dh]));
            GG[(size_t)m * 16 + dh] = -1.4426950409f * __expf(a.in[I_ALOG][i * 16 + dh]) * softplusf_(bf2f(P[(size_t)m * PW + PC_ALPHA + dh]) + a.in[I_DTB][i * 16 + dh]); }
        __syncthreads();
    }
}
__device__ __forceinline__ void ph_post(const Args& a, int i) {
    const int tid = opaque_tid(), lane = tid & 63, wave = __builtin_amdgcn_readfirstlane(tid >> 6);
    const int gw = blockIdx.x * NWAVES + wave, NGW = gridDim.x * NWAVES;
    const bf16* SC = (const bf16*)(a.ws + WS_SC); constexpr size_t S1 = (size_t)NTOK * 1024;
    const bf16* Vb = SC + 2 * S1; const float* GT = (const float*)(SC + 12 * S1); const float* Y = (const float*)(a.ws + WS_Y); const float* OG = Y + 2 * S1;
    const float* BON = (const float*)(a.ws + WS_SMALL); const bf16* P = (const bf16*)(a.ws + WS_P); bf16* O = (bf16*)(a.ws + WS_O);
    const float* lnw = a.in[I_LNW] + i * 1024; const float* lnb = a.in[I_LNB] + i * 1024; const float* gnw = a.in[I_GNW] + i * 128;
    for (int m = gw; m < NTOK; m += NGW) {
        for (int h = 0; h < 16; ++h) { const size_t o = (size_t)m * 1024 + h * 64 + lane; const float v = bf2f(Vb[o]); float acc = 0.f;
#pragma unroll
            for (int d = 0; d < 2; ++d) { const float y = Y[d * S1 + o]; const float mu = wave_sum(y) * (1.0f / 64.0f); const float dy = y - mu; const float var = wave_sum(dy * dy) * (1.0f / 64.0f);
                acc += dy * (1.0f / sqrtf(var + GN_EPS)) * lnw[h * 64 + lane] + lnb[h * 64 + lane] + BON[((size_t)m * 2 + d) * 16 + h] * v; }
            O[(size_t)m * D + h * 64 + lane] = (bf16)f2bf(acc * GT[o]); }
        for (int h = 0; h < 8; ++h) { float ov[2]; float ss = 0.f;
#pragma unroll
            for (int e = 0; e < 2; ++e) { const size_t o = (size_t)m * 1024 + h * 128 + lane + 64 * e; ov[e] = OG[o] + OG[S1 + o]; ss += ov[e] * ov[e]; }
            const float rs = 1.0f / sqrtf(wave_sum(ss) * (1.0f / 128.0f) + RMS_EPS);
#pragma unroll
            for (int e = 0; e < 2; ++e) { const int j = lane + 64 * e; const float z = bf2f(P[(size_t)m * PW + PC_Z + h * 128 + j]);
                O[(size_t)m * D + 1024 + h * 128 + j] = (bf16)f2bf(ov[e] * rs * gnw[j] * siluf_(z)); } }
    }
}

constexpr int PH_PER_LAYER = 9, N_PHASES = 2 + 4 * PH_PER_LAYER;
__host__ __device__ inline bool phase_exists(int ph) { if (ph == 0 || ph == N_PHASES - 1) return true; const int l = (ph - 1) / PH_PER_LAYER, k = (ph - 1) % PH_PER_LAYER; return (l & 1) ? !(k == 2 || k == 3 || k == 4) : true; }

#define RUN(ph) (a.ph_lo <= (ph) && (ph) < a.ph_hi)
#define SEAM(ph) do { if ((ph) + 1 < a.ph_hi) xcd_barrier(bar); } while (0)
#define SEAMX(ph) xcd_barrier(bar)
template <int L> __device__ __forceinline__ void run_layer(const Args& a, LAS unsigned char* lds, const XcdBarrier& bar) {
    constexpr int l = L, pb = 1 + PH_PER_LAYER * L, i = L >> 1;
    const int G = gridDim.x, bx = blockIdx.x;
    bf16* H = (bf16*)(a.ws + WS_H); bf16* O = (bf16*)(a.ws + WS_O); bf16* P = (bf16*)(a.ws + WS_P);
    const float* modl = (const float*)(a.ws + WS_MOD) + (size_t)l * 9 * 12288;
    if (RUN(pb + 0)) { ph_norm(a, l, 0); SEAM(pb + 0); }
#ifdef DUP_NORM
    if (RUN(pb + 0)) { ph_norm(a, l, 0); SEAMX(pb + 0); }
#endif
    if constexpr ((L & 1) == 0) {
        if (RUN(pb + 1)) { pg8::Gemm g{H, (const bf16*)(a.ws + WS_WIN) + (size_t)i * PW * 2048, NTOK, PW, 2048, 2048, 2048, 0, 0}; pg8::StaticOrder S; S.init(NTOK, PW, G, bx);
            pg8::EpiBf16 E{P, PW}; pg8::gemm_phase<pg8::EpiBf16, pg8::StaticOrder, true, true>(lds, g, S, E); SEAM(pb + 1); }
#ifdef DUP_GIN
        if (RUN(pb + 1)) { pg8::Gemm g{H, (const bf16*)(a.ws + WS_WIN) + (size_t)i * PW * 2048, NTOK, PW, 2048, 2048, 2048, 0, 0}; pg8::StaticOrder S; S.init(NTOK, PW, G, bx);
            pg8::EpiBf16 E{P, PW}; pg8::gemm_phase<pg8::EpiBf16, pg8::StaticOrder, true, true>(lds, g, S, E); SEAMX(pb + 1); }
#endif
        if (RUN(pb + 2)) { ph_prep(a, lds, i); SEAM(pb + 2); }
#ifdef DUP_PREP
        if (RUN(pb + 2)) { ph_prep(a, lds, i); SEAMX(pb + 2); }
#endif
        if (RUN(pb + 3)) { ph_scan(a, lds, i); SEAM(pb + 3); }
#ifdef DUP_SCAN
        if (RUN(pb + 3)) { ph_scan(a, lds, i); SEAMX(pb + 3); }
#endif
        if (RUN(pb + 4)) { ph_post(a, i); SEAM(pb + 4); }
#ifdef DUP_POST
        if (RUN(pb + 4)) { ph_post(a, i); SEAMX(pb + 4); }
#endif
        if (RUN(pb + 5)) { pg8::Gemm g{O, (const bf16*)(a.ws + WS_WOUT) + (size_t)i * 2048 * 2048, NTOK, 2048, 2048, 2048, 2048, 0, 0}; pg8::StaticOrder S; S.init(NTOK, 2048, G, bx);
            pg8::EpiResid E{l == 0 ? a.in[I_XP] : nullptr, a.in[I_XS], a.out, modl + 2 * 2048, nullptr};
            pg8::gemm_phase<pg8::EpiResid, pg8::StaticOrder, true, true>(lds, g, S, E); SEAM(pb + 5); }
    } else {
        if (RUN(pb + 1)) { ph_pool(a); SEAM(pb + 1); }
#ifdef DUP_POOL
        if (RUN(pb + 1)) { ph_pool(a); SEAMX(pb + 1); }
#endif
        if (RUN(pb + 5)) { pg8::Gemm g{O, (const bf16*)(a.ws + WS_WPOOL) + (size_t)i * 2048 * 512, NTOK, 2048, 512, 2048, 512, 1, 512}; pg8::StaticOrder S; S.init(NTOK, 2048, G, bx);
            pg8::EpiResid E{nullptr, nullptr, a.out, modl + 2 * 2048, a.in[I_POOLS] + i * 2048};
            pg8::gemm_phase<pg8::EpiResid, pg8::StaticOrder, true, true>(lds, g, S, E); SEAM(pb + 5); }
    }
    if (RUN(pb + 6)) { ph_norm(a, l, 1); SEAM(pb + 6); }
    if (RUN(pb + 7)) { pg8::Gemm g{H, (const bf16*)(a.ws + WS_WGU) + (size_t)l * 11264 * 2048, NTOK, 11264, 2048, 2048, 2048, 0, 0}; pg8::StaticOrder S; S.init(NTOK, 11264, G, bx);
        pg8::EpiSwiGLU E{P, DFF}; pg8::gemm_phase<pg8::EpiSwiGLU, pg8::StaticOrder, true, true>(lds, g, S, E); SEAM(pb + 7); }
#ifdef DUP_GGU
    if (RUN(pb + 7)) { pg8::Gemm g{H, (const bf16*)(a.ws + WS_WGU) + (size_t)l * 11264 * 2048, NTOK, 11264, 2048, 2048, 2048, 0, 0}; pg8::StaticOrder S; S.init(NTOK, 11264, G, bx);
        pg8::EpiSwiGLU E{P, DFF}; pg8::gemm_phase<pg8::EpiSwiGLU, pg8::StaticOrder, true, true>(lds, g, S, E); SEAMX(pb + 7); }
#endif
    if (RUN(pb + 8)) { pg8::Gemm g{P, (const bf16*)(a.ws + WS_WDN) + (size_t)l * 2048 * DFF, NTOK, 2048, DFF, DFF, DFF, 0, 0}; pg8::StaticOrder S; S.init(NTOK, 2048, G, bx);
        pg8::EpiResid E{nullptr, nullptr, a.out, modl + 5 * 2048, nullptr};
        pg8::gemm_phase<pg8::EpiResid, pg8::StaticOrder, true, true>(lds, g, S, E); SEAM(pb + 8); }
}

__global__ void __launch_bounds__(NTHR, 2) fwd(Args a) {
    extern __shared__ __attribute__((aligned(16))) unsigned char lds_raw[];
    LAS unsigned char* lds = (LAS unsigned char*)lds_raw;
    const int tid = threadIdx.x;
    volatile LAS unsigned* MISC = (volatile LAS unsigned*)(lds + LDS_MISC);
    for (int u = tid; u < (LDS_BYTES - LDS_STAGE) / 4; u += NTHR) ((LAS unsigned*)(lds + LDS_STAGE))[u] = 0u;
    __syncthreads();
    XcdBarrier bar; bar.bar = (unsigned*)(a.ws + WS_CTL) + CW_BAR; bar.x = 0; bar.st = nullptr;
    const bool multi = a.ph_hi - a.ph_lo > 1;
    if (multi) bar = xcd_barrier_post((unsigned*)(a.ws + WS_CTL) + CW_BAR, MISC + 8);
    if (RUN(0)) { ph_pre(a, lds); SEAM(0); }
#ifdef DUP_PRE
    if (RUN(0)) { ph_pre(a, lds); SEAMX(0); }
#endif
    run_layer<0>(a, lds, bar);
    run_layer<1>(a, lds, bar);
    run_layer<2>(a, lds, bar);
    run_layer<3>(a, lds, bar);
    if (RUN(N_PHASES - 1)) ph_final(a);
}
#undef RUN
#undef SEAM
#undef SEAMX

#ifndef MK_ONE_LAUNCH
#define MK_ONE_LAUNCH 1
#endif
extern "C" void kernel_launch(void* const* d_in, const int* in_sizes, int n_in, void* d_out, int out_size, void* d_ws, size_t ws_size, hipStream_t stream) {
    static int grid = 0;
    if (grid == 0) {
        if (n_in != N_IN || ws_size < WS_END) { fprintf(stderr, "kernel_launch: expected %d inputs and >= %zu bytes of workspace; got %d, %zu\n", (int)N_IN, (size_t)WS_END, n_in, ws_size); grid = -1; return; }
        int dev = 0, cus = 0, per_cu = 0;
        if (hipGetDevice(&dev) != hipSuccess || hipDeviceGetAttribute(&cus, hipDeviceAttributeMultiprocessorCount, dev) != hipSuccess) { grid = -1; return; }
        if (hipFuncSetAttribute((const void*)fwd, hipFuncAttributeMaxDynamicSharedMemorySize, LDS_BYTES) != hipSuccess) { fprintf(stderr, "kernel_launch: hipFuncSetAttribute failed\n"); grid = -1; return; }
        if (hipOccupancyMaxActiveBlocksPerMultiprocessor(&per_cu, (const void*)fwd, NTHR, LDS_BYTES) != hipSuccess || per_cu < 1) fprintf(stderr, "kernel_launch: occupancy query reports %d\n", per_cu);
        (void)hipGetLastError();
        grid = cus;
    }
    if (grid < 0) return;
    if (hipMemsetAsync((char*)d_ws + WS_CTL, 0, CTL_ZERO_BYTES, stream) != hipSuccess) return;
    Args a{};
    for (int i = 0; i < N_IN; ++i) a.in[i] = (const float*)d_in[i];
    a.out = (float*)d_out; a.ws = (unsigned char*)d_ws;
#if MK_ONE_LAUNCH
    a.ph_lo = 0; a.ph_hi = N_PHASES;
    hipLaunchKernelGGL(fwd, dim3(grid), dim3(NTHR), LDS_BYTES, stream, a);
#else
    for (int ph = 0; ph < N_PHASES; ++ph) { if (!phase_exists(ph)) continue; a.ph_lo = ph; a.ph_hi = ph + 1; hipLaunchKernelGGL(fwd, dim3(grid), dim3(NTHR), LDS_BYTES, stream, a); }
#endif
}
```

Measured before the change: 6.855 ms.

## Interleave RWKV and DeltaNet scratch per token-head and stage params in LDS

Scratch buffers for the RWKV-7 operands (r, a, v, k, b, log-decay) and the DeltaNet q/k/v are now interleaved per (token, head) record instead of sitting in separate planar arrays. Each chunk load in the recurrent scan then reads one contiguous block per head rather than strided rows across many planes. The prep phase also stages the per-channel mixing parameters and conv weights in LDS. It computes r/k/v once per head, replaces tanhf with an exp-based form, and batches the LoRA-input loads four at a time. In exchange it uses more LDS and registers, and the prep, scan and post phases must all agree on the new offsets.

Result: faster. 6.657 ms (-2.9%).

```diff
diff --git a/kernel.hip b/kernel.hip
--- a/kernel.hip
+++ b/kernel.hip
@@ -486,8 +486,7 @@
 
 __device__ __forceinline__ void rwkv_task(const Args& a, int i, int s, int h, int d, int lane, LAS float* wscr) {
     constexpr size_t S1 = (size_t)NTOK * 1024;
-    const bf16* SCb = (const bf16*)(a.ws + WS_SC);
-    const bf16 *Rb = SCb, *Ab = SCb + S1, *Vb = SCb + 2 * S1, *Kb = SCb + (3 + d) * S1, *Bb = SCb + (5 + d) * S1, *LWb = SCb + (7 + d) * S1;
+    const bf16* RW = (const bf16*)(a.ws + WS_SC);
     float* Y = (float*)(a.ws + WS_Y) + d * S1;
     const int T = s < 16 ? 256 : 1024; const int row0 = s < 16 ? s * 256 : NPROMPT + (s - 16) * 1024;
     const int c = lane & 15, q = lane >> 4;
@@ -512,12 +511,12 @@
 #pragma unroll
     for (int n = 0; n < 4; ++n) { mlt[n] = (4 * q + n) < c; mle[n] = (4 * q + n) <= c; eye[n] = (4 * q + n) == c ? 1.f : 0.f; }
     const int nch = T >> 4;
-    const size_t hoff = (size_t)h * 64 + 4 * q;
+    const int kof = (3 + d) * 64, bof = (5 + d) * 64, lof = (7 + d) * 64;
     v2u nr[4], na[4], nk[4], nb[4], nlw[4], nv[4];
     for (int ch = 0; ch < nch; ++ch) {
-        { const int tok = d ? T - 1 - (16 * ch + c) : 16 * ch + c; const size_t o = (size_t)(row0 + tok) * 1024 + hoff;
-#pragma unroll
-            for (int g = 0; g < 4; ++g) { nr[g] = *(const v2u*)(Rb + o + 16 * g); na[g] = *(const v2u*)(Ab + o + 16 * g); nk[g] = *(const v2u*)(Kb + o + 16 * g); nb[g] = *(const v2u*)(Bb + o + 16 * g); nlw[g] = *(const v2u*)(LWb + o + 16 * g); nv[g] = *(const v2u*)(Vb + o + 16 * g); } }
+        { const int tok = d ? T - 1 - (16 * ch + c) : 16 * ch + c; const bf16* rw = RW + ((size_t)(row0 + tok) * 16 + h) * 576 + 4 * q;
+#pragma unroll
+            for (int g = 0; g < 4; ++g) { nr[g] = *(const v2u*)(rw + 16 * g); na[g] = *(const v2u*)(rw + 64 + 16 * g); nk[g] = *(const v2u*)(rw + kof + 16 * g); nb[g] = *(const v2u*)(rw + bof + 16 * g); nlw[g] = *(const v2u*)(rw + lof + 16 * g); nv[g] = *(const v2u*)(rw + 128 + 16 * g); } }
         Frag f_at[2], f_rt[2], f_bt[2], f_kt[2], f_bh[2], f_kh[2], f_v[2];
 #pragma unroll
         for (int g = 0; g < 4; ++g) {
@@ -587,8 +586,7 @@
     return f; }
 __device__ __forceinline__ void gdn_task(const Args& a, int i, int s, int h, int d, int vb, int lane, LAS float* wscr) {
     constexpr size_t S1 = (size_t)NTOK * 1024;
-    const bf16* SCb = (const bf16*)(a.ws + WS_SC);
-    const bf16 *Qb = SCb + 9 * S1, *KDb = SCb + 10 * S1, *VDb = SCb + 11 * S1;
+    const bf16* GD = (const bf16*)(a.ws + WS_SC) + 9 * S1;
     const float* BETA = (const float*)(a.ws + WS_SMALL) + (size_t)NTOK * 32; const float* GG = BETA + (size_t)NTOK * 16;
     float* O = (float*)(a.ws + WS_Y) + 2 * S1 + d * S1;
     const int T = s < 16 ? 256 : 1024; const int row0 = s < 16 ? s * 256 : NPROMPT + (s - 16) * 1024;
@@ -615,11 +613,11 @@
     for (int n = 0; n < 4; ++n) eye[n] = (4 * q + n) == c ? 1.f : 0.f;
     const int nch = T >> 4;
     Frag nk[4], nq[4], nv; float nbeta, ng;
-    { const int tok = d ? T - 1 - c : c; const size_t row = row0 + tok; const size_t o = row * 1024 + h * 128 + 4 * q;
-#pragma unroll
-        for (int ks = 0; ks < 4; ++ks) { const v2u k0 = *(const v2u*)(KDb + o + 32 * ks), k1 = *(const v2u*)(KDb + o + 32 * ks + 16), q0 = *(const v2u*)(Qb + o + 32 * ks), q1 = *(const v2u*)(Qb + o + 32 * ks + 16);
+    { const int tok = d ? T - 1 - c : c; const size_t row = row0 + tok; const bf16* gd = GD + (row * 8 + h) * 384 + 4 * q;
+#pragma unroll
+        for (int ks = 0; ks < 4; ++ks) { const v2u k0 = *(const v2u*)(gd + 128 + 32 * ks), k1 = *(const v2u*)(gd + 128 + 32 * ks + 16), q0 = *(const v2u*)(gd + 32 * ks), q1 = *(const v2u*)(gd + 32 * ks + 16);
             nk[ks].u[0] = k0.x; nk[ks].u[1] = k0.y; nk[ks].u[2] = k1.x; nk[ks].u[3] = k1.y; nq[ks].u[0] = q0.x; nq[ks].u[1] = q0.y; nq[ks].u[2] = q1.x; nq[ks].u[3] = q1.y; }
-        { const v2u v0 = *(const v2u*)(VDb + o + 32 * vb), v1 = *(const v2u*)(VDb + o + 32 * vb + 16); nv.u[0] = v0.x; nv.u[1] = v0.y; nv.u[2] = v1.x; nv.u[3] = v1.y; }
+        { const v2u v0 = *(const v2u*)(gd + 256 + 32 * vb), v1 = *(const v2u*)(gd + 256 + 32 * vb + 16); nv.u[0] = v0.x; nv.u[1] = v0.y; nv.u[2] = v1.x; nv.u[3] = v1.y; }
         nbeta = BETA[row * 16 + d * 8 + h]; ng = GG[row * 16 + d * 8 + h]; }
     for (int ch = 0; ch < nch; ++ch) {
         const float beta = nbeta, gl = ng;
@@ -664,11 +662,11 @@
             for (int kt = 0; kt < 8; ++kt) { const v2u w = sKd[kt * 64 + lane]; Frag fK; fK.u[0] = w.x; fK.u[1] = w.y; fK.u[2] = 0u; fK.u[3] = 0u; S[kt][vt] = mma(fK, fVn, S[kt][vt] * eGC); }
         }
         asm volatile("" ::: "memory");
-        { const int chn = ch + 1 < nch ? ch + 1 : ch; const int tok = d ? T - 1 - (16 * chn + c) : 16 * chn + c; const size_t row = row0 + tok; const size_t o = row * 1024 + h * 128 + 4 * q;
-#pragma unroll
-            for (int ks = 0; ks < 4; ++ks) { const v2u k0 = *(const v2u*)(KDb + o + 32 * ks), k1 = *(const v2u*)(KDb + o + 32 * ks + 16), q0 = *(const v2u*)(Qb + o + 32 * ks), q1 = *(const v2u*)(Qb + o + 32 * ks + 16);
+        { const int chn = ch + 1 < nch ? ch + 1 : ch; const int tok = d ? T - 1 - (16 * chn + c) : 16 * chn + c; const size_t row = row0 + tok; const bf16* gd = GD + (row * 8 + h) * 384 + 4 * q;
+#pragma unroll
+            for (int ks = 0; ks < 4; ++ks) { const v2u k0 = *(const v2u*)(gd + 128 + 32 * ks), k1 = *(const v2u*)(gd + 128 + 32 * ks + 16), q0 = *(const v2u*)(gd + 32 * ks), q1 = *(const v2u*)(gd + 32 * ks + 16);
                 nk[ks].u[0] = k0.x; nk[ks].u[1] = k0.y; nk[ks].u[2] = k1.x; nk[ks].u[3] = k1.y; nq[ks].u[0] = q0.x; nq[ks].u[1] = q0.y; nq[ks].u[2] = q1.x; nq[ks].u[3] = q1.y; }
-            { const v2u v0 = *(const v2u*)(VDb + o + 32 * vb), v1 = *(const v2u*)(VDb + o + 32 * vb + 16); nv.u[0] = v0.x; nv.u[1] = v0.y; nv.u[2] = v1.x; nv.u[3] = v1.y; }
+            { const v2u v0 = *(const v2u*)(gd + 256 + 32 * vb), v1 = *(const v2u*)(gd + 256 + 32 * vb + 16); nv.u[0] = v0.x; nv.u[1] = v0.y; nv.u[2] = v1.x; nv.u[3] = v1.y; }
             nbeta = BETA[row * 16 + d * 8 + h]; ng = GG[row * 16 + d * 8 + h]; }
     }
     if (s < 16) { float* so = a.out + OUT_SDL + ((((size_t)s * 2 + i) * 2 + d) * 8 + h) * 16384 + 32 * vb + c;
@@ -704,24 +702,33 @@
     const int tid = opaque_tid(), lane = tid & 63, wave = __builtin_amdgcn_readfirstlane(tid >> 6);
     const int c = lane & 15, q = lane >> 4;
     const bf16* P = (const bf16*)(a.ws + WS_P);
-    bf16* SC = (bf16*)(a.ws + WS_SC); constexpr size_t S1 = (size_t)NTOK * 1024;
-    bf16 *Rb = SC, *Ab = SC + S1, *Vb = SC + 2 * S1, *Kb = SC + 3 * S1, *Bb = SC + 5 * S1, *Wb = SC + 7 * S1, *Qb = SC + 9 * S1, *KDb = SC + 10 * S1, *VDb = SC + 11 * S1;
-    float* GT = (float*)(SC + 12 * S1);
+    bf16* RW = (bf16*)(a.ws + WS_SC); constexpr size_t S1 = (size_t)NTOK * 1024;
+    bf16* GD = RW + 9 * S1; float* GT = (float*)(RW + 12 * S1);
     float* BON = (float*)(a.ws + WS_SMALL); float* BETA = BON + (size_t)NTOK * 32; float* GG = BETA + (size_t)NTOK * 16;
     const float* MU = a.in[I_MU] + i * CPA;
     const bf16* W2T = (const bf16*)(a.ws + WS_LORA) + (size_t)i * 2 * 1024 * 64;
     const bf16* A2T = (const bf16*)(a.ws + WS_LORA) + (size_t)4 * 1024 * 64 + (size_t)i * 2 * 1024 * 64;
     const bf16* G2T = (const bf16*)(a.ws + WS_LORA) + (size_t)8 * 1024 * 64 + (size_t)i * 1024 * 160;
     LAS bf16* la = (LAS bf16*)lds;
+    LAS float* lpar = (LAS float*)(lds + 40960);
+    LAS float* lcw = (LAS float*)(lds + 40960 + 40960);
+    for (int idx = tid; idx < 10 * 1024; idx += NTHR) { const int p = idx >> 10, ch = idx & 1023;
+        const float v = p < 3 ? MU[p * 1024 + ch] : (p == 3 ? a.in[I_KK][i * 1024 + ch] : (p == 4 ? a.in[I_KA][i * 1024 + ch] : (p == 5 ? a.in[I_RK][i * 1024 + ch] : (p < 8 ? a.in[I_W0][(i * 2 + p - 6) * 1024 + ch] : a.in[I_A0][(i * 2 + p - 8) * 1024 + ch]))));
+        lpar[idx] = v; }
+    for (int idx = tid; idx < 3 * 3072; idx += NTHR) lcw[idx] = a.in[I_CONVW][(size_t)i * 3 * 3072 + idx];
+    __syncthreads();
     for (int tile = blockIdx.x; tile < NTOK / 48; tile += gridDim.x) {
         const int m0 = tile * 48;
-        for (int idx = tid; idx < 48 * 416; idx += NTHR) {
-            const int tt = idx / 416, jj = idx - tt * 416; const int m = m0 + tt; bool samp; int T, t; tok_info(m, samp, T, t);
-            int dt; bool valid; shift_nb(samp, T, t, jj & 3, dt, valid);
-            const float x = bf2f(P[(size_t)m * PW + PC_LORA + jj]); const float xs = valid ? bf2f(P[(size_t)(m + dt) * PW + PC_LORA + jj]) : 0.f;
-            float v = x + (xs - x) * MU[3072 + jj];
-            if (jj < 128) v = tanhf(v); else if (jj >= 256) v = sigmoidf_(v);
-            la[tt * LA_LD + jj] = (bf16)f2bf(v);
+        for (int it = 0; it < 10; ++it) {
+            float xv[4], xsv[4]; int jjv[4], ttv[4];
+#pragma unroll
+            for (int u = 0; u < 4; ++u) { const int idx = tid + NTHR * (4 * it + u); const bool ok = idx < 48 * 416; const int tt = ok ? idx / 416 : 0, jj = ok ? idx - tt * 416 : 0; jjv[u] = ok ? jj : -1; ttv[u] = tt;
+                const int m = m0 + tt; bool samp; int T, t; tok_info(m, samp, T, t); int dt; bool valid; shift_nb(samp, T, t, jj & 3, dt, valid);
+                xv[u] = bf2f(P[(size_t)m * PW + PC_LORA + jj]); xsv[u] = valid ? bf2f(P[(size_t)(m + dt) * PW + PC_LORA + jj]) : 0.f; }
+#pragma unroll
+            for (int u = 0; u < 4; ++u) { const int jj = jjv[u]; if (jj >= 0) { float v = xv[u] + (xsv[u] - xv[u]) * MU[3072 + jj];
+                if (jj < 128) { const float e = __expf(2.0f * v); v = 1.0f - 2.0f / (e + 1.0f); } else if (jj >= 256) v = sigmoidf_(v);
+                la[ttv[u] * LA_LD + jj] = (bf16)f2bf(v); } }
         }
         __syncthreads();
 #pragma unroll 1
@@ -730,18 +737,22 @@
             int dtn[4]; bool vn[4];
 #pragma unroll
             for (int n = 0; n < 4; ++n) shift_nb(samp, T, t, n, dtn[n], vn[n]);
-            float ss = 0.f;
-#pragma unroll 1
-            for (int nt = 0; nt < 4; ++nt) { const int ch = hd * 64 + 16 * nt + 4 * q; const bf16* pk = P + (size_t)m * PW + 1024 + ch;
-                const v2u wk = *(const v2u*)pk; const f32x4 muk = *(const f32x4*)(MU + 1024 + ch), kkw = *(const f32x4*)(a.in[I_KK] + i * 1024 + ch);
-                const float xk[4] = {bflo(wk.x), bfhi(wk.x), bflo(wk.y), bfhi(wk.y)};
-#pragma unroll
-                for (int n = 0; n < 4; ++n) { const float nk = vn[n] ? bf2f(pk[(long)dtn[n] * PW + n]) : 0.f; const float kkr = (xk[n] + (nk - xk[n]) * muk[n]) * kkw[n]; ss += kkr * kkr; } }
+            float r_[4][4], k_[4][4], v_[4][4]; float ss = 0.f;
+#pragma unroll
+            for (int nt = 0; nt < 4; ++nt) { const int ch = hd * 64 + 16 * nt + 4 * q; const bf16* pr = P + (size_t)m * PW + ch;
+                const v2u wr = *(const v2u*)pr, wk = *(const v2u*)(pr + 1024), wv = *(const v2u*)(pr + 2048);
+                const f32x4 mur = *(const LAS f32x4*)(lpar + ch), muk = *(const LAS f32x4*)(lpar + 1024 + ch), muv = *(const LAS f32x4*)(lpar + 2048 + ch), kkw = *(const LAS f32x4*)(lpar + 3072 + ch);
+                const float xr[4] = {bflo(wr.x), bfhi(wr.x), bflo(wr.y), bfhi(wr.y)}, xk[4] = {bflo(wk.x), bfhi(wk.x), bflo(wk.y), bfhi(wk.y)}, xv[4] = {bflo(wv.x), bfhi(wv.x), bflo(wv.y), bfhi(wv.y)};
+#pragma unroll
+                for (int n = 0; n < 4; ++n) { const bf16* pn = pr + (long)dtn[n] * PW + n;
+                    const float nr = vn[n] ? bf2f(pn[0]) : 0.f, nk = vn[n] ? bf2f(pn[1024]) : 0.f, nv = vn[n] ? bf2f(pn[2048]) : 0.f;
+                    r_[nt][n] = xr[n] + (nr - xr[n]) * mur[n]; k_[nt][n] = xk[n] + (nk - xk[n]) * muk[n]; v_[nt][n] = xv[n] + (nv - xv[n]) * muv[n];
+                    const float kkr = k_[nt][n] * kkw[n]; ss += kkr * kkr; } }
             ss += __shfl_xor(ss, 16); ss += __shfl_xor(ss, 32);
             const float kn = 1.0f / sqrtf(ss + 1e-12f);
             float bon0 = 0.f, bon1 = 0.f;
             const LAS bf16* lrow = la + (16 * mt + c) * LA_LD + 8 * q;
-#pragma unroll 1
+#pragma unroll
             for (int nt = 0; nt < 4; ++nt) {
                 f32x4 wl0 = F4Z, wl1 = F4Z, al0 = F4Z, al1 = F4Z, gl = F4Z;
 #pragma unroll
@@ -756,29 +767,25 @@
 #pragma unroll
                 for (int ks = 0; ks < 5; ++ks) { Frag b, w; v4u x = *(const LAS v4u*)(lrow + 256 + 32 * ks); b.u[0] = x.x; b.u[1] = x.y; b.u[2] = x.z; b.u[3] = x.w;
                     x = *(const v4u*)(G2T + ((size_t)hd * 64 + 16 * nt + c) * 160 + 32 * ks + 8 * q); w.u[0] = x.x; w.u[1] = x.y; w.u[2] = x.z; w.u[3] = x.w; gl = mma(w, b, gl); }
-                const int ch = hd * 64 + 16 * nt + 4 * q; const size_t o = (size_t)m * 1024 + ch; const bf16* pr = P + (size_t)m * PW + ch;
-                const v2u wr = *(const v2u*)pr, wk = *(const v2u*)(pr + 1024), wv = *(const v2u*)(pr + 2048);
-                const f32x4 mur = *(const f32x4*)(MU + ch), muk = *(const f32x4*)(MU + 1024 + ch), muv = *(const f32x4*)(MU + 2048 + ch);
-                const f32x4 kkw = *(const f32x4*)(a.in[I_KK] + i * 1024 + ch), kaw = *(const f32x4*)(a.in[I_KA] + i * 1024 + ch), rkw = *(const f32x4*)(a.in[I_RK] + i * 1024 + ch);
-                const f32x4 w00 = *(const f32x4*)(a.in[I_W0] + (i * 2 + 0) * 1024 + ch), w01 = *(const f32x4*)(a.in[I_W0] + (i * 2 + 1) * 1024 + ch);
-                const f32x4 a00 = *(const f32x4*)(a.in[I_A0] + (i * 2 + 0) * 1024 + ch), a01 = *(const f32x4*)(a.in[I_A0] + (i * 2 + 1) * 1024 + ch);
-                const float xr[4] = {bflo(wr.x), bfhi(wr.x), bflo(wr.y), bfhi(wr.y)}, xk[4] = {bflo(wk.x), bfhi(wk.x), bflo(wk.y), bfhi(wk.y)}, xv[4] = {bflo(wv.x), bfhi(wv.x), bflo(wv.y), bfhi(wv.y)};
-                float r_[4], v_[4], kk[4], lw0[4], lw1[4], kd0[4], kd1[4], b0[4], b1[4];
-#pragma unroll
-                for (int n = 0; n < 4; ++n) { const bf16* pn = pr + (long)dtn[n] * PW + n;
-                    const float nr = vn[n] ? bf2f(pn[0]) : 0.f, nk = vn[n] ? bf2f(pn[1024]) : 0.f, nv = vn[n] ? bf2f(pn[2048]) : 0.f;
-                    r_[n] = xr[n] + (nr - xr[n]) * mur[n]; const float k_ = xk[n] + (nk - xk[n]) * muk[n]; v_[n] = xv[n] + (nv - xv[n]) * muv[n];
-                    kk[n] = k_ * kkw[n] * kn;
+                const int ch = hd * 64 + 16 * nt + 4 * q; const size_t o = (size_t)m * 1024 + ch;
+                bf16* rw = RW + ((size_t)m * 16 + hd) * 576 + 16 * nt + 4 * q;
+                const f32x4 kkw = *(const LAS f32x4*)(lpar + 3072 + ch), kaw = *(const LAS f32x4*)(lpar + 4096 + ch), rkw = *(const LAS f32x4*)(lpar + 5120 + ch);
+                const f32x4 w00 = *(const LAS f32x4*)(lpar + 6144 + ch), w01 = *(const LAS f32x4*)(lpar + 7168 + ch), a00 = *(const LAS f32x4*)(lpar + 8192 + ch), a01 = *(const LAS f32x4*)(lpar + 9216 + ch);
+                float kk[4], lw0[4], lw1[4], kd0[4], kd1[4], b0[4], b1[4];
+#pragma unroll
+                for (int n = 0; n < 4; ++n) { const float kx = k_[nt][n];
+                    kk[n] = kx * kkw[n] * kn;
                     const float ic0 = sigmoidf_(a00[n] + al0[n]), ic1 = sigmoidf_(a01[n] + al1[n]);
                     lw0[n] = -0.6065306597f * 1.4426950409f * sigmoidf_(w00[n] + wl0[n]); lw1[n] = -0.6065306597f * 1.4426950409f * sigmoidf_(w01[n] + wl1[n]);
-                    kd0[n] = k_ * (1.0f + (ic0 - 1.0f) * kaw[n]); kd1[n] = k_ * (1.0f + (ic1 - 1.0f) * kaw[n]); b0[n] = kk[n] * ic0; b1[n] = kk[n] * ic1;
-                    bon0 += r_[n] * kd0[n] * rkw[n]; bon1 += r_[n] * kd1[n] * rkw[n]; }
-                *(v2u*)(Rb + o) = (v2u){cvtpk(r_[0], r_[1]), cvtpk(r_[2], r_[3])}; *(v2u*)(Vb + o) = (v2u){cvtpk(v_[0], v_[1]), cvtpk(v_[2], v_[3])};
-                *(v2u*)(Ab + o) = (v2u){cvtpk(-kk[0], -kk[1]), cvtpk(-kk[2], -kk[3])};
-                *(v2u*)(Kb + o) = (v2u){cvtpk(kd0[0], kd0[1]), cvtpk(kd0[2], kd0[3])}; *(v2u*)(Kb + S1 + o) = (v2u){cvtpk(kd1[0], kd1[1]), cvtpk(kd1[2], kd1[3])};
-                *(v2u*)(Bb + o) = (v2u){cvtpk(b0[0], b0[1]), cvtpk(b0[2], b0[3])}; *(v2u*)(Bb + S1 + o) = (v2u){cvtpk(b1[0], b1[1]), cvtpk(b1[2], b1[3])};
-                *(v2u*)(Wb + o) = (v2u){cvtpk(lw0[0], lw0[1]), cvtpk(lw0[2], lw0[3])}; *(v2u*)(Wb + S1 + o) = (v2u){cvtpk(lw1[0], lw1[1]), cvtpk(lw1[2], lw1[3])};
+                    kd0[n] = kx * (1.0f + (ic0 - 1.0f) * kaw[n]); kd1[n] = kx * (1.0f + (ic1 - 1.0f) * kaw[n]); b0[n] = kk[n] * ic0; b1[n] = kk[n] * ic1;
+                    bon0 += r_[nt][n] * kd0[n] * rkw[n]; bon1 += r_[nt][n] * kd1[n] * rkw[n]; }
+                *(v2u*)(rw) = (v2u){cvtpk(r_[nt][0], r_[nt][1]), cvtpk(r_[nt][2], r_[nt][3])}; *(v2u*)(rw + 128) = (v2u){cvtpk(v_[nt][0], v_[nt][1]), cvtpk(v_[nt][2], v_[nt][3])};
+                *(v2u*)(rw + 64) = (v2u){cvtpk(-kk[0], -kk[1]), cvtpk(-kk[2], -kk[3])};
+                *(v2u*)(rw + 192) = (v2u){cvtpk(kd0[0], kd0[1]), cvtpk(kd0[2], kd0[3])}; *(v2u*)(rw + 256) = (v2u){cvtpk(kd1[0], kd1[1]), cvtpk(kd1[2], kd1[3])};
+                *(v2u*)(rw + 320) = (v2u){cvtpk(b0[0], b0[1]), cvtpk(b0[2], b0[3])}; *(v2u*)(rw + 384) = (v2u){cvtpk(b1[0], b1[1]), cvtpk(b1[2], b1[3])};
+                *(v2u*)(rw + 448) = (v2u){cvtpk(lw0[0], lw0[1]), cvtpk(lw0[2], lw0[3])}; *(v2u*)(rw + 512) = (v2u){cvtpk(lw1[0], lw1[1]), cvtpk(lw1[2], lw1[3])};
                 *(f32x4*)(GT + o) = gl;
+                __builtin_amdgcn_sched_barrier(0);
             }
             bon0 += __shfl_xor(bon0, 16); bon0 += __shfl_xor(bon0, 32); bon1 += __shfl_xor(bon1, 16); bon1 += __shfl_xor(bon1, 32);
             if (q == 0) { BON[((size_t)m * 2 + 0) * 16 + hd] = bon0; BON[((size_t)m * 2 + 1) * 16 + hd] = bon1; }
@@ -786,7 +793,7 @@
 #pragma unroll 1
         for (int r3 = 0; r3 < 3; ++r3) {
             const int unit = wave + 8 * r3; const int hd = unit / 3, mt = unit - hd * 3; const int m = m0 + 16 * mt + c; bool samp; int T, t; tok_info(m, samp, T, t);
-            const bool hp = t > 0, hn = t + 1 < T; const float* cw = a.in[I_CONVW] + (size_t)i * 3 * 3072;
+            const bool hp = t > 0, hn = t + 1 < T;
             float sqk[2] = {0.f, 0.f};
 #pragma unroll
             for (int pass = 0; pass < 2; ++pass) {
@@ -796,16 +803,16 @@
 #pragma unroll
                 for (int part = 0; part < 3; ++part) {
                     if (pass == 0 && part == 2) continue;
-                    bf16* dst = part == 0 ? Qb : (part == 1 ? KDb : VDb); const float sc = part < 2 ? scl[part] : 1.f; float acc = 0.f;
-#pragma unroll 2
+                    bf16* dst = GD + ((size_t)m * 8 + hd) * 384 + part * 128 + 4 * q; const float sc = part < 2 ? scl[part] : 1.f; float acc = 0.f;
+#pragma unroll 4
                     for (int g = 0; g < 8; ++g) { const int ch = part * 1024 + hd * 128 + 16 * g + 4 * q; const bf16* pp = P + (size_t)m * PW + PC_GDN + ch;
                         const v2u x1 = *(const v2u*)pp; v2u x0 = {0u, 0u}, x2 = {0u, 0u}; if (hp) x0 = *(const v2u*)(pp - PW); if (hn) x2 = *(const v2u*)(pp + PW);
-                        const f32x4 c0 = *(const f32x4*)(cw + ch), c1 = *(const f32x4*)(cw + 3072 + ch), c2 = *(const f32x4*)(cw + 2 * 3072 + ch);
+                        const f32x4 c0 = *(const LAS f32x4*)(lcw + ch), c1 = *(const LAS f32x4*)(lcw + 3072 + ch), c2 = *(const LAS f32x4*)(lcw + 2 * 3072 + ch);
                         float val[4];
                         val[0] = siluf_(bflo(x0.x) * c0[0] + bflo(x1.x) * c1[0] + bflo(x2.x) * c2[0]); val[1] = siluf_(bfhi(x0.x) * c0[1] + bfhi(x1.x) * c1[1] + bfhi(x2.x) * c2[1]);
                         val[2] = siluf_(bflo(x0.y) * c0[2] + bflo(x1.y) * c1[2] + bflo(x2.y) * c2[2]); val[3] = siluf_(bfhi(x0.y) * c0[3] + bfhi(x1.y) * c1[3] + bfhi(x2.y) * c2[3]);
                         if (pass == 0) acc += (val[0] * val[0] + val[1] * val[1]) + (val[2] * val[2] + val[3] * val[3]);
-                        else *(v2u*)(dst + (size_t)m * 1024 + hd * 128 + 16 * g + 4 * q) = (v2u){cvtpk(val[0] * sc, val[1] * sc), cvtpk(val[2] * sc, val[3] * sc)}; }
+                        else *(v2u*)(dst + 16 * g) = (v2u){cvtpk(val[0] * sc, val[1] * sc), cvtpk(val[2] * sc, val[3] * sc)}; }
                     if (pass == 0) sqk[part] = acc;
                 }
             }
@@ -820,11 +827,11 @@
     const int tid = opaque_tid(), lane = tid & 63, wave = __builtin_amdgcn_readfirstlane(tid >> 6);
     const int gw = blockIdx.x * NWAVES + wave, NGW = gridDim.x * NWAVES;
     const bf16* SC = (const bf16*)(a.ws + WS_SC); constexpr size_t S1 = (size_t)NTOK * 1024;
-    const bf16* Vb = SC + 2 * S1; const float* GT = (const float*)(SC + 12 * S1); const float* Y = (const float*)(a.ws + WS_Y); const float* OG = Y + 2 * S1;
+    const float* GT = (const float*)(SC + 12 * S1); const float* Y = (const float*)(a.ws + WS_Y); const float* OG = Y + 2 * S1;
     const float* BON = (const float*)(a.ws + WS_SMALL); const bf16* P = (const bf16*)(a.ws + WS_P); bf16* O = (bf16*)(a.ws + WS_O);
     const float* lnw = a.in[I_LNW] + i * 1024; const float* lnb = a.in[I_LNB] + i * 1024; const float* gnw = a.in[I_GNW] + i * 128;
     for (int m = gw; m < NTOK; m += NGW) {
-        for (int h = 0; h < 16; ++h) { const size_t o = (size_t)m * 1024 + h * 64 + lane; const float v = bf2f(Vb[o]); float acc = 0.f;
+        for (int h = 0; h < 16; ++h) { const size_t o = (size_t)m * 1024 + h * 64 + lane; const float v = bf2f(SC[((size_t)m * 16 + h) * 576 + 128 + lane]); float acc = 0.f;
 #pragma unroll
             for (int d = 0; d < 2; ++d) { const float y = Y[d * S1 + o]; const float mu = wave_sum(y) * (1.0f / 64.0f); const float dy = y - mu; const float var = wave_sum(dy * dy) * (1.0f / 64.0f);
                 acc += dy * (1.0f / sqrtf(var + GN_EPS)) * lnw[h * 64 + lane] + lnb[h * 64 + lane] + BON[((size_t)m * 2 + d) * 16 + h] * v; }
```
